# Optimization experiments

Hardware: AMD Instinct MI355X
Metric: run time of the kernel (lower is better)

## Reference

```python
"""One inference step of a 2-layer hybrid streaming encoder trunk (YOCO-style dual path).

Layer 0 (mixer A): pre-RMSNorm -> chunked gMLP spatial gating unit (128-position chunks,
  8 channel groups, each with its own 128x128 block-lower-triangular position-mixing matrix,
  chunk-causal at CHUNK=64) -> residual; pre-RMSNorm -> SwiGLU FFN -> residual.
Shared K/V: from the residual stream after the last A layer: RMSNorm -> single K/V projection
  (8 KV heads x 64) -> per-head RMSNorm on keys. Computed once, read by every B layer.
Layer 1 (mixer B): pre-RMSNorm -> own query projection (64 heads x 64) + per-head q RMSNorm,
  sliding-window GQA over the shared K/V, window = 2 whole chunks behind plus own chunk,
  learned per-head attention sinks, no positional encoding -> residual; SwiGLU FFN -> residual.

Inputs:
  x_prompt (BATCH, SEQ, D_MODEL)        first SEQ frames of BATCH new streams (positions 0..SEQ-1)
  x_sample (DEC_BATCH, DEC_SEQ, D_MODEL) next frames of DEC_BATCH running streams
                                        (positions PAST_LEN..PAST_LEN+DEC_SEQ-1)
  cache_k, cache_v (DEC_BATCH, WINDOW, N_KV_HEADS, HEAD_DIM)  shared K/V rows of positions
                                        PAST_LEN-WINDOW..PAST_LEN-1 (keys already q/k-normed)
  followed by all weights.
Outputs (tuple):
  y_prompt          (BATCH, SEQ, D_MODEL)
  y_sample          (DEC_BATCH, DEC_SEQ, D_MODEL)
  new_k_prompt      (BATCH, WINDOW, N_KV_HEADS, HEAD_DIM)   last WINDOW shared-key rows of the prompt
  new_v_prompt      (BATCH, WINDOW, N_KV_HEADS, HEAD_DIM)
  new_k_sample      (DEC_BATCH, DEC_SEQ, N_KV_HEADS, HEAD_DIM) shared-key rows of the new frames
  new_v_sample      (DEC_BATCH, DEC_SEQ, N_KV_HEADS, HEAD_DIM)
  new_sgu_v_sample  (N_A_LAYERS, DEC_BATCH, DEC_SEQ, SGU_WIDTH) normalised v rows of the new
                                        frames (first rows of a new 128-position SGU chunk)
"""
import jax, jax.numpy as jnp
from jax import lax

D_MODEL = 4096
BATCH = 2
SEQ = 4096
DEPTH = 2
DEC_BATCH = 8
DEC_SEQ = 32

CHUNK = 64
N_A_LAYERS = DEPTH // 2
N_B_LAYERS = DEPTH - N_A_LAYERS
SGU_CHUNK = 128
SGU_GROUPS = 8
SGU_WIDTH = D_MODEL
SGU_GROUP_WIDTH = SGU_WIDTH // SGU_GROUPS
HEAD_DIM = 64
N_HEADS = D_MODEL // HEAD_DIM
N_KV_HEADS = 8
GQA = N_HEADS // N_KV_HEADS
WINDOW = 128
WINDOW_CHUNKS = WINDOW // CHUNK
D_FF = ((8 * D_MODEL // 3 + 255) // 256) * 256
NEG = -1e30


def rmsnorm(x, g, eps=1e-6):
    xf = x.astype(jnp.float32)
    y = xf * lax.rsqrt(jnp.mean(xf * xf, axis=-1, keepdims=True) + eps)
    return (y * g.astype(jnp.float32)).astype(x.dtype)


def layernorm(x, g, b, eps=1e-5):
    xf = x.astype(jnp.float32)
    mu = jnp.mean(xf, axis=-1, keepdims=True)
    xc = xf - mu
    y = xc * lax.rsqrt(jnp.mean(xc * xc, axis=-1, keepdims=True) + eps)
    return (y * g.astype(jnp.float32) + b.astype(jnp.float32)).astype(x.dtype)


def swiglu(x, w_gate, w_up, w_down):
    return (jax.nn.silu(x @ w_gate) * (x @ w_up)) @ w_down


def chunk_causal_mask(n):
    idx = jnp.arange(n) // CHUNK
    return idx[:, None] >= idx[None, :]


def sgu_mixer(x, w_in, ln_g, ln_b, w_s, b_s, w_out, prompt):
    """u * (W_s v + b) within 128-position chunks, per channel group."""
    B, S, _ = x.shape
    u, v = jnp.split(jax.nn.gelu(x @ w_in, approximate=False), 2, axis=-1)
    v = layernorm(v, ln_g, ln_b)
    ws = jnp.where(chunk_causal_mask(SGU_CHUNK)[None], w_s, 0.0)
    if prompt:
        vb = v.reshape(B, S // SGU_CHUNK, SGU_CHUNK, SGU_GROUPS, SGU_GROUP_WIDTH)
        mixed = jnp.einsum('gij,bnjgc->bnigc', ws, vb) + b_s.T[:, :, None]
    else:
        vb = v.reshape(B, S, SGU_GROUPS, SGU_GROUP_WIDTH)
        mixed = jnp.einsum('gij,bjgc->bigc', ws[:, :S, :S], vb) + b_s[:, :S].T[:, :, None]
    mixed = mixed.reshape(B, S, SGU_WIDTH)
    return (u * mixed) @ w_out, v


def shared_kv(h, norm_kv, w_kv, k_norm):
    B, S, _ = h.shape
    kv = rmsnorm(h, norm_kv) @ w_kv
    k, v = jnp.split(kv, 2, axis=-1)
    k = rmsnorm(k.reshape(B, S, N_KV_HEADS, HEAD_DIM), k_norm)
    v = v.reshape(B, S, N_KV_HEADS, HEAD_DIM)
    return k, v


def sink_softmax(s, sinks):
    """softmax over keys plus one learned sink logit per head; sink column dropped."""
    col = jnp.broadcast_to(sinks.astype(jnp.float32).reshape(N_KV_HEADS, GQA, 1, 1),
                           s.shape[:-1] + (1,))
    return jax.nn.softmax(jnp.concatenate([s, col], axis=-1), axis=-1)[..., :-1]


def project_q(hn, w_q, q_norm):
    B, S, _ = hn.shape
    q = (hn @ w_q).reshape(B, S, N_KV_HEADS, GQA, HEAD_DIM)
    return rmsnorm(q, q_norm)


def swa_prompt(hn, w_q, q_norm, sinks, w_o, k, v):
    B, S, _ = hn.shape
    nc = S // CHUNK
    nkb = (WINDOW_CHUNKS + 1) * CHUNK
    q = project_q(hn, w_q, q_norm).reshape(B, nc, CHUNK, N_KV_HEADS, GQA, HEAD_DIM)
    pad = ((0, 0), (WINDOW_CHUNKS * CHUNK, 0), (0, 0), (0, 0))
    kp = jnp.pad(k, pad).reshape(B, nc + WINDOW_CHUNKS, CHUNK, N_KV_HEADS, HEAD_DIM)
    vp = jnp.pad(v, pad).reshape(B, nc + WINDOW_CHUNKS, CHUNK, N_KV_HEADS, HEAD_DIM)
    kb = jnp.concatenate([kp[:, j:j + nc] for j in range(WINDOW_CHUNKS + 1)], axis=2)
    vb = jnp.concatenate([vp[:, j:j + nc] for j in range(WINDOW_CHUNKS + 1)], axis=2)
    s = jnp.einsum('bcqkgd,bcskd->bckgqs', q, kb,
                   preferred_element_type=jnp.float32) * (HEAD_DIM ** -0.5)
    valid = (jnp.arange(nc)[:, None] + jnp.arange(nkb)[None, :] // CHUNK - WINDOW_CHUNKS) >= 0
    s = jnp.where(valid[None, :, None, None, None, :], s, NEG)
    p = sink_softmax(s, sinks).astype(v.dtype)
    o = jnp.einsum('bckgqs,bcskd->bcqkgd', p, vb).reshape(B, S, N_HEADS * HEAD_DIM)
    return o @ w_o


def swa_sample(hn, w_q, q_norm, sinks, w_o, k_all, v_all):
    B, T, _ = hn.shape
    q = project_q(hn, w_q, q_norm)
    s = jnp.einsum('btkgd,bskd->bkgts', q, k_all,
                   preferred_element_type=jnp.float32) * (HEAD_DIM ** -0.5)
    p = sink_softmax(s, sinks).astype(v_all.dtype)
    o = jnp.einsum('bkgts,bskd->btkgd', p, v_all).reshape(B, T, N_HEADS * HEAD_DIM)
    return o @ w_o


def trunk(x, cache_k, cache_v, norm_a, w_sgu_in, sgu_ln_g, sgu_ln_b, w_sgu_s, b_sgu_s,
          w_sgu_out, norm_kv, w_kv, k_norm, norm_b, w_q, q_norm, sinks, w_o,
          norm_ffn, w_ffn_gate, w_ffn_up, w_ffn_down):
    prompt = cache_k is None
    h = x
    v_rows = []
    k = v = None
    for l in range(DEPTH):
        if l < N_A_LAYERS:
            a = l
            out, vr = sgu_mixer(rmsnorm(h, norm_a[a]), w_sgu_in[a], sgu_ln_g[a], sgu_ln_b[a],
                                w_sgu_s[a], b_sgu_s[a], w_sgu_out[a], prompt)
            h = h + out
            if not prompt:
                v_rows.append(vr)
        else:
            if l == N_A_LAYERS:
                k, v = shared_kv(h, norm_kv, w_kv, k_norm)
            b = l - N_A_LAYERS
            hn = rmsnorm(h, norm_b[b])
            if prompt:
                out = swa_prompt(hn, w_q[b], q_norm[b], sinks[b], w_o[b], k, v)
            else:
                k_all = jnp.concatenate([cache_k, k], axis=1)
                v_all = jnp.concatenate([cache_v, v], axis=1)
                out = swa_sample(hn, w_q[b], q_norm[b], sinks[b], w_o[b], k_all, v_all)
            h = h + out
        h = h + swiglu(rmsnorm(h, norm_ffn[l]), w_ffn_gate[l], w_ffn_up[l], w_ffn_down[l])
    return h, k, v, v_rows


def setup_inputs(seed: int = 0) -> dict:
    key = jax.random.key(seed)
    ks = jax.random.split(key, 32)
    f32 = jnp.float32

    def nrm(k, shape, scale):
        return jax.random.normal(k, shape, f32) * scale

    def gain(k, shape):
        return 1.0 + 0.02 * jax.random.normal(k, shape, f32)

    return {
        "x_prompt": nrm(ks[0], (BATCH, SEQ, D_MODEL), 1.0),
        "x_sample": nrm(ks[1], (DEC_BATCH, DEC_SEQ, D_MODEL), 1.0),
        "cache_k": nrm(ks[2], (DEC_BATCH, WINDOW, N_KV_HEADS, HEAD_DIM), 1.0),
        "cache_v": nrm(ks[3], (DEC_BATCH, WINDOW, N_KV_HEADS, HEAD_DIM), 1.0),
        "norm_a": gain(ks[4], (N_A_LAYERS, D_MODEL)),
        "w_sgu_in": nrm(ks[5], (N_A_LAYERS, D_MODEL, 2 * SGU_WIDTH), D_MODEL ** -0.5),
        "sgu_ln_g": gain(ks[6], (N_A_LAYERS, SGU_WIDTH)),
        "sgu_ln_b": nrm(ks[7], (N_A_LAYERS, SGU_WIDTH), 0.02),
        "w_sgu_s": nrm(ks[8], (N_A_LAYERS, SGU_GROUPS, SGU_CHUNK, SGU_CHUNK), SGU_CHUNK ** -0.5),
        "b_sgu_s": gain(ks[9], (N_A_LAYERS, SGU_GROUPS, SGU_CHUNK)),
        "w_sgu_out": nrm(ks[10], (N_A_LAYERS, SGU_WIDTH, D_MODEL), SGU_WIDTH ** -0.5),
        "norm_kv": gain(ks[11], (D_MODEL,)),
        "w_kv": nrm(ks[12], (D_MODEL, 2 * N_KV_HEADS * HEAD_DIM), D_MODEL ** -0.5),
        "k_norm": gain(ks[13], (HEAD_DIM,)),
        "norm_b": gain(ks[14], (N_B_LAYERS, D_MODEL)),
        "w_q": nrm(ks[15], (N_B_LAYERS, D_MODEL, N_HEADS * HEAD_DIM), D_MODEL ** -0.5),
        "q_norm": gain(ks[16], (N_B_LAYERS, HEAD_DIM)),
        "sinks": nrm(ks[17], (N_B_LAYERS, N_HEADS), 0.5),
        "w_o": nrm(ks[18], (N_B_LAYERS, N_HEADS * HEAD_DIM, D_MODEL), (N_HEADS * HEAD_DIM) ** -0.5),
        "norm_ffn": gain(ks[19], (DEPTH, D_MODEL)),
        "w_ffn_gate": nrm(ks[20], (DEPTH, D_MODEL, D_FF), D_MODEL ** -0.5),
        "w_ffn_up": nrm(ks[21], (DEPTH, D_MODEL, D_FF), D_MODEL ** -0.5),
        "w_ffn_down": nrm(ks[22], (DEPTH, D_FF, D_MODEL), D_FF ** -0.5),
    }


def reference(x_prompt, x_sample, cache_k, cache_v, norm_a, w_sgu_in, sgu_ln_g, sgu_ln_b,
              w_sgu_s, b_sgu_s, w_sgu_out, norm_kv, w_kv, k_norm, norm_b, w_q, q_norm,
              sinks, w_o, norm_ffn, w_ffn_gate, w_ffn_up, w_ffn_down):
    weights = (norm_a, w_sgu_in, sgu_ln_g, sgu_ln_b, w_sgu_s, b_sgu_s, w_sgu_out,
               norm_kv, w_kv, k_norm, norm_b, w_q, q_norm, sinks, w_o,
               norm_ffn, w_ffn_gate, w_ffn_up, w_ffn_down)
    y_prompt, k_p, v_p, _ = trunk(x_prompt, None, None, *weights)
    new_k_prompt = k_p[:, -WINDOW:]
    new_v_prompt = v_p[:, -WINDOW:]
    y_sample, new_k_sample, new_v_sample, v_rows = trunk(x_sample, cache_k, cache_v, *weights)
    new_sgu_v_sample = jnp.stack(v_rows, axis=0)
    return (y_prompt, y_sample, new_k_prompt, new_v_prompt, new_k_sample, new_v_sample,
            new_sgu_v_sample)
```

## Files before the change

kernel.hip:

```cpp
#include <hip/hip_runtime.h>
#include <cstdio>
#include <cstdint>
#define MK_ONE_LAUNCH 1
namespace pg8 {
#define PG8_LAS __attribute__((address_space(3)))
typedef unsigned short bf16_t;
typedef short bf16x8 __attribute__((ext_vector_type(8)));
typedef float f32x4 __attribute__((ext_vector_type(4)));
typedef unsigned u32x4 __attribute__((ext_vector_type(4)));
constexpr int BM = 256, BK = 64, HALF = 128, HTB = HALF * BK * 2  , STAGE_BYTES = 8 * HTB, NXCD = 8, WGM = 8;

__host__ __device__ __forceinline__ int lds_byte(int r, int c) { const int st = (r >> 4) * 2 + (c >> 5), rr = r & 15, cc = c & 31, ob = rr * 64 + cc * 2; return st * 1024 + (ob ^ (((ob >> 9) & 1) << 5)); }
__host__ __device__ __forceinline__ void stage_rc(int b, int& R, int& C) { const int st = b / 1024, sb = b % 1024, swz = sb ^ (((sb >> 9) & 1) << 5); R = (st >> 1) * 16 + swz / 64; C = (st & 1) * 32 + (swz % 64) / 2; }
__host__ __device__ __forceinline__ int perm32(int rho) { const int n = rho >> 4, i = rho & 15; return 8 * (i >> 2) + 4 * n + (i & 3); }

struct Unit { int pm, pn; };
struct Gemm { const bf16_t* A; const bf16_t* Bt; int M, N, K; };

struct StaticOrder {
    int nM, nN, nwg, G, c;
    __host__ __device__ void init(int M, int N, int G_, int c_) { nM = M / BM; nN = N / BM; nwg = nM * nN; G = G_; c = c_; }
    __host__ __device__ bool next(int i, Unit& u) const {
        const long L = (long)i * G + c; if (L >= nwg) return false;
        int wgid = (int)L; { const int q = nwg / NXCD, r = nwg % NXCD, xcd = wgid % NXCD, off = wgid / NXCD; wgid = (xcd < r ? xcd * (q + 1) : r * (q + 1) + (xcd - r) * q) + off; }
        const int nig = WGM * nN, gid = wgid / nig, fm = gid * WGM, gsz = (nM - fm) < WGM ? (nM - fm) : WGM;
        u.pm = fm + ((wgid % nig) % gsz); u.pn = (wgid % nig) / gsz; return true;
    }
    __device__ __forceinline__ void a_ready(const Unit&) const {}
    __device__ __forceinline__ void done(const Unit&) const {}
};

__device__ __forceinline__ unsigned cvt_pk_bf16(float lo, float hi) { unsigned r; asm volatile("v_cvt_pk_bf16_f32 %0, %1, %2" : "=v"(r) : "v"(lo), "v"(hi)); return r; }
typedef float f32x2 __attribute__((ext_vector_type(2)));
__device__ __forceinline__ f32x2 gelu_pk(f32x2 v) {
    const f32x2 av = __builtin_elementwise_abs(v), d = av * 0.2316418882f + 1.0f;
    f32x2 t; t.x = __builtin_amdgcn_rcpf(d.x); t.y = __builtin_amdgcn_rcpf(d.y);
    f32x2 q = t * 0.5307027145f + (-0.7265760135f); q = q * t + 0.7107068705f; q = q * t + (-0.142248368f); q = q * t + 0.127414796f; q = q * t;
    const f32x2 s = (v * v) * (-0.72134752044f);
    f32x2 e; e.x = __builtin_amdgcn_exp2f(s.x); e.y = __builtin_amdgcn_exp2f(s.y);
    const f32x2 m = v * (q * e), r = v - m;
    f32x2 o; o.x = v.x < 0.f ? m.x : r.x; o.y = v.y < 0.f ? m.y : r.y; return o;
}


struct SplitOrder : StaticOrder {
    int nblk; int nhalf;
    __device__ bool next(int i, Unit& u) const {
        if (c >= nblk) return false;
        const long L = (long)i * nblk + c; if (L >= nwg) return false;
        int wgid = (int)L; { const int q = nwg / NXCD, r = nwg % NXCD, xcd = wgid % NXCD, off = wgid / NXCD; wgid = (xcd < r ? xcd * (q + 1) : r * (q + 1) + (xcd - r) * q) + off; }
        const int nig = WGM * nN, gid = wgid / nig, fm = gid * WGM, gsz = (nM - fm) < WGM ? (nM - fm) : WGM;
        u.pm = fm + ((wgid % nig) % gsz); u.pn = (wgid % nig) / gsz; if (nhalf) u.pn = (u.pn & 1) * nhalf + (u.pn >> 1); return true;
    }
};
struct PanelOrder : StaticOrder {
    __device__ bool next(int i, Unit& u) const {
        if (G != 256 || nM != 32 || nN != 16) return StaticOrder::next(i, u);
        if (i >= 2) return false;
        const int x = c & 7, j = c >> 3;
        u.pm = 4 * x + 2 * i + (j & 1); u.pn = j >> 1; return true;
    }
};
struct ExtOrder : StaticOrder {
    int nextra;
    __device__ bool next(int i, Unit& u) const {
        const long L = (long)i * G + c;
        if (L < nwg) return StaticOrder::next(i, u);
        if (L < nwg + nextra) { u.pm = 32; u.pn = (int)(L - nwg); return true; }
        return false;
    }
};
typedef unsigned long long u64;
constexpr float FIX_SCALE = 16777216.0f, FIX_INV = 1.0f / 16777216.0f;
__device__ __forceinline__ u64 f2fixu(float v) { return (u64)(v * FIX_SCALE); }
__device__ __forceinline__ u64 f2fixs(float v) { return (u64)(long long)(v * FIX_SCALE); }
__device__ __forceinline__ void fix_add(u64* p, u64 v) { (void)__hip_atomic_fetch_add(p, v, __ATOMIC_RELAXED, __HIP_MEMORY_SCOPE_AGENT); }
__device__ __forceinline__ float rstd_of(const u64* ssq, int row) { return rsqrtf((float)ssq[row] * (FIX_INV * (1.0f / 4096.0f)) + 1e-6f); }
__device__ __forceinline__ float sum4(const f32x4& v) { return (v[0] + v[1]) + (v[2] + v[3]); }
__device__ __forceinline__ float ssq4(const f32x4& v) { return (v[0] * v[0] + v[1] * v[1]) + (v[2] * v[2] + v[3] * v[3]); }
__device__ __forceinline__ u32x4 pack8(const f32x4& a, const f32x4& b) { u32x4 w; w.x = cvt_pk_bf16(a[0], a[1]); w.y = cvt_pk_bf16(a[2], a[3]); w.z = cvt_pk_bf16(b[0], b[1]); w.w = cvt_pk_bf16(b[2], b[3]); return w; }

struct EpiSguIn {
    static constexpr bool PERM = true, AFTER_DRAIN = false;
    bf16_t* UV; const u64* ssq; u64* lnsum; u64* lnssq;
    __device__ __forceinline__ void operator()(const f32x4 (&acc)[2][2][4][2], const Unit& u, int wr, int wc, int fr, int fq) const {
        const int row0 = u.pm * BM + wr * 64 + fr, col0 = u.pn * BM + wc * 32 + 8 * fq;
        const bool isv = u.pn >= 16;
        float rs[2][4];
#pragma unroll
        for (int ai = 0; ai < 2; ++ai)
#pragma unroll
            for (int m = 0; m < 4; ++m) rs[ai][m] = rstd_of(ssq, row0 + ai * HALF + m * 16);
#pragma unroll
        for (int ai = 0; ai < 2; ++ai)
#pragma unroll
            for (int m = 0; m < 4; ++m) {
                const int row = row0 + ai * HALF + m * 16;
                float s1 = 0.f, s2 = 0.f;
                bf16_t* rowp = UV + (size_t)row * 8192 + col0;
#pragma unroll
                for (int bj = 0; bj < 2; ++bj) {
                    f32x4 v0 = acc[ai][bj][m][0] * rs[ai][m], v1 = acc[ai][bj][m][1] * rs[ai][m];
                    if (isv) {
                        const f32x2 a = gelu_pk((f32x2){v0[0], v0[1]}), b = gelu_pk((f32x2){v0[2], v0[3]}), c = gelu_pk((f32x2){v1[0], v1[1]}), d = gelu_pk((f32x2){v1[2], v1[3]});
                        v0 = (f32x4){a.x, a.y, b.x, b.y}; v1 = (f32x4){c.x, c.y, d.x, d.y};
                        s1 += sum4(v0) + sum4(v1); s2 += ssq4(v0) + ssq4(v1); }
                    *(u32x4*)(rowp + bj * HALF) = pack8(v0, v1);
                }
                if (isv) {
                    s1 += __shfl_xor(s1, 16); s1 += __shfl_xor(s1, 32); s2 += __shfl_xor(s2, 16); s2 += __shfl_xor(s2, 32);
                    if (fq == 0) { fix_add(lnsum + row, f2fixs(s1)); fix_add(lnssq + row, f2fixu(s2)); }
                }
            }
    }
    static constexpr bool TAIL_SPLIT = false;
    __device__ __forceinline__ void tail(int row, int cg, int pn, int q, f32x4 v0, f32x4 v1) const {
        const int col = pn * BM + (cg >> 2) * HALF + q * 32 + 8 * (cg & 3);
        const float rs = rstd_of(ssq, row);
        v0 = v0 * rs; v1 = v1 * rs;
        if (pn >= 16) { const f32x2 a = gelu_pk((f32x2){v0[0], v0[1]}), b = gelu_pk((f32x2){v0[2], v0[3]}), c = gelu_pk((f32x2){v1[0], v1[1]}), d = gelu_pk((f32x2){v1[2], v1[3]});
            v0 = (f32x4){a.x, a.y, b.x, b.y}; v1 = (f32x4){c.x, c.y, d.x, d.y}; }
        *(u32x4*)(UV + (size_t)row * 8192 + col) = pack8(v0, v1);
        if (pn >= 16) {
            float s1 = sum4(v0) + sum4(v1), s2 = ssq4(v0) + ssq4(v1);
            s1 += __shfl_xor(s1, 1); s1 += __shfl_xor(s1, 2); s1 += __shfl_xor(s1, 4); s2 += __shfl_xor(s2, 1); s2 += __shfl_xor(s2, 2); s2 += __shfl_xor(s2, 4);
            if (cg == 0) { fix_add(lnsum + row, f2fixs(s1)); fix_add(lnssq + row, f2fixu(s2)); }
        }
    }
};
template <bool RES_F32, bool XBOUT, bool OUT_F32> struct EpiRes {
    static constexpr bool PERM = true, AFTER_DRAIN = false;
    const float* res; const float* res_hi; float* out; bf16_t* XB; u64* ssq_out;
    __device__ __forceinline__ static f32x4 lo4(const u32x4& w) { return (f32x4){__builtin_bit_cast(float, w.x << 16), __builtin_bit_cast(float, w.x & 0xffff0000u), __builtin_bit_cast(float, w.y << 16), __builtin_bit_cast(float, w.y & 0xffff0000u)}; }
    __device__ __forceinline__ static f32x4 hi4(const u32x4& w) { return (f32x4){__builtin_bit_cast(float, w.z << 16), __builtin_bit_cast(float, w.z & 0xffff0000u), __builtin_bit_cast(float, w.w << 16), __builtin_bit_cast(float, w.w & 0xffff0000u)}; }
    __device__ __forceinline__ void operator()(const f32x4 (&acc)[2][2][4][2], const Unit& u, int wr, int wc, int fr, int fq) const {
        const int row0 = u.pm * BM + wr * 64 + fr, col0 = u.pn * BM + wc * 32 + 8 * fq;
        const float* rbase = u.pm < 32 ? res : res_hi;
#pragma unroll
        for (int ai = 0; ai < 2; ++ai) {
            f32x4 r[4][2][2];
#pragma unroll
            for (int m = 0; m < 4; ++m) { const size_t off = (size_t)(row0 + ai * HALF + m * 16) * 4096 + col0;
#pragma unroll
                for (int bj = 0; bj < 2; ++bj) {
                    if (RES_F32) { r[m][bj][0] = *(const f32x4*)(rbase + off + bj * HALF); r[m][bj][1] = *(const f32x4*)(rbase + off + bj * HALF + 4); }
                    else { const u32x4 w = *(const u32x4*)(XB + off + bj * HALF); r[m][bj][0] = lo4(w); r[m][bj][1] = hi4(w); } } }
#pragma unroll
            for (int m = 0; m < 4; ++m) { const int row = row0 + ai * HALF + m * 16; const size_t off = (size_t)row * 4096 + col0; float ss = 0.f;
#pragma unroll
                for (int bj = 0; bj < 2; ++bj) { const f32x4 o0 = r[m][bj][0] + acc[ai][bj][m][0], o1 = r[m][bj][1] + acc[ai][bj][m][1];
                    if (OUT_F32) { *(f32x4*)(out + off + bj * HALF) = o0; *(f32x4*)(out + off + bj * HALF + 4) = o1; }
                    if (XBOUT) { *(u32x4*)(XB + off + bj * HALF) = pack8(o0, o1); ss += ssq4(o0) + ssq4(o1); } }
                if (XBOUT) { ss += __shfl_xor(ss, 16); ss += __shfl_xor(ss, 32); if (fq == 0) fix_add(ssq_out + row, f2fixu(ss)); } }
            asm volatile("" ::: "memory");
        }
    }
    static constexpr bool TAIL_SPLIT = false;
    __device__ __forceinline__ void tail(int row, int cg, int pn, int q, f32x4 v0, f32x4 v1) const {
        const size_t off = (size_t)row * 4096 + pn * BM + (cg >> 2) * HALF + q * 32 + 8 * (cg & 3);
        f32x4 r0, r1;
        if (RES_F32) { r0 = *(const f32x4*)(res_hi + off); r1 = *(const f32x4*)(res_hi + off + 4); }
        else { const u32x4 w = *(const u32x4*)(XB + off); r0 = lo4(w); r1 = hi4(w); }
        const f32x4 o0 = r0 + v0, o1 = r1 + v1;
        if (OUT_F32) { *(f32x4*)(out + off) = o0; *(f32x4*)(out + off + 4) = o1; }
        if (XBOUT) {
            *(u32x4*)(XB + off) = pack8(o0, o1);
            float ss = ssq4(o0) + ssq4(o1); ss += __shfl_xor(ss, 1); ss += __shfl_xor(ss, 2); ss += __shfl_xor(ss, 4);
            if (cg == 0) fix_add(ssq_out + row, f2fixu(ss));
        }
    }
};
struct EpiSwiglu {
    static constexpr bool PERM = true, AFTER_DRAIN = false;
    bf16_t* ACT; const u64* ssq;
    __device__ __forceinline__ void operator()(const f32x4 (&acc)[2][2][4][2], const Unit& u, int wr, int wc, int fr, int fq) const {
        const int row0 = u.pm * BM + wr * 64 + fr, col0 = u.pn * HALF + wc * 32 + 8 * fq;
        float rs[2][4];
#pragma unroll
        for (int ai = 0; ai < 2; ++ai)
#pragma unroll
            for (int m = 0; m < 4; ++m) rs[ai][m] = rstd_of(ssq, row0 + ai * HALF + m * 16);
#pragma unroll
        for (int ai = 0; ai < 2; ++ai)
#pragma unroll
            for (int m = 0; m < 4; ++m) {
                const int row = row0 + ai * HALF + m * 16; f32x4 o[2];
#pragma unroll
                for (int n = 0; n < 2; ++n) { const f32x4 g = acc[ai][0][m][n] * rs[ai][m], up = acc[ai][1][m][n] * rs[ai][m];
#pragma unroll
                    for (int j = 0; j < 4; ++j) o[n][j] = g[j] * __builtin_amdgcn_rcpf(1.0f + __builtin_amdgcn_exp2f(-1.44269504f * g[j])) * up[j]; }
                *(u32x4*)(ACT + (size_t)row * 11008 + col0) = pack8(o[0], o[1]);
            }
    }
    static constexpr bool TAIL_SPLIT = true;
    __device__ __forceinline__ void tail(int row, int cg, int pn, int q, f32x4 g, f32x4 up) const {
        const float rs = rstd_of(ssq, row);
        g = g * rs; up = up * rs; f32x4 o;
#pragma unroll
        for (int j = 0; j < 4; ++j) o[j] = g[j] * __builtin_amdgcn_rcpf(1.0f + __builtin_amdgcn_exp2f(-1.44269504f * g[j])) * up[j];
        typedef unsigned u32x2t __attribute__((ext_vector_type(2)));
        u32x2t w; w.x = cvt_pk_bf16(o[0], o[1]); w.y = cvt_pk_bf16(o[2], o[3]);
        *(u32x2t*)(ACT + (size_t)row * 11008 + pn * HALF + q * 32 + 4 * cg) = w;
    }
};
constexpr size_t OUT_KP = 34603008, OUT_VP = 34734080, OUT_KS = 34865152, OUT_VS = 34996224, OUT_SGUV = 35127296;
struct EpiQKV {
    static constexpr bool PERM = true, AFTER_DRAIN = false;
    bf16_t *KB, *VB, *QB; float* out; const u64* ssq; const float* kg; const float* qg;
    __device__ __forceinline__ void operator()(const f32x4 (&acc)[2][2][4][2], const Unit& u, int wr, int wc, int fr, int fq) const {
        const int row0 = u.pm * BM + wr * 64 + fr;
        const bool isk = u.pn < 2, isq = u.pn >= 4, isv = !isk && !isq;
        const int hidx = (isk ? u.pn : (isq ? u.pn - 4 : u.pn - 2)) * 4 + wc;
        bf16_t* const kvb = isk ? KB : VB; const size_t o_s = isk ? OUT_KS : OUT_VS, o_p = isk ? OUT_KP : OUT_VP;
        const float* gp = (u.pn < 2) ? kg : qg;
        f32x4 gv[2][2];
#pragma unroll
        for (int bj = 0; bj < 2; ++bj)
#pragma unroll
            for (int n = 0; n < 2; ++n) gv[bj][n] = *(const f32x4*)(gp + 32 * bj + 8 * fq + 4 * n);
        const float gs = isq ? 0.125f : 1.0f;
        float rs[2][4];
#pragma unroll
        for (int ai = 0; ai < 2; ++ai)
#pragma unroll
            for (int m = 0; m < 4; ++m) rs[ai][m] = rstd_of(ssq, row0 + ai * HALF + m * 16);
#pragma unroll
        for (int ai = 0; ai < 2; ++ai)
#pragma unroll
            for (int m = 0; m < 4; ++m) {
                const int row = row0 + ai * HALF + m * 16;
                f32x4 t[2][2]; float ss = 0.f;
#pragma unroll
                for (int bj = 0; bj < 2; ++bj)
#pragma unroll
                    for (int n = 0; n < 2; ++n) { t[bj][n] = acc[ai][bj][m][n] * rs[ai][m]; ss += ssq4(t[bj][n]); }
                if (!isv) {
                    ss += __shfl_xor(ss, 16); ss += __shfl_xor(ss, 32);
                    const float r = rsqrtf(ss * (1.0f / 64.0f) + 1e-6f) * gs;
#pragma unroll
                    for (int bj = 0; bj < 2; ++bj)
#pragma unroll
                        for (int n = 0; n < 2; ++n) t[bj][n] = t[bj][n] * r * gv[bj][n];
                }
                if (isq) {
                    bf16_t* p = QB + (size_t)row * 4096 + hidx * 64 + 8 * fq;
#pragma unroll
                    for (int bj = 0; bj < 2; ++bj) *(u32x4*)(p + 32 * bj) = pack8(t[bj][0], t[bj][1]);
                } else {
                    const int kr = row < 8192 ? row : 8192 + 160 * ((row - 8192) >> 5) + 128 + ((row - 8192) & 31);
                    bf16_t* p = kvb + (size_t)kr * 512 + hidx * 64 + 8 * fq;
#pragma unroll
                    for (int bj = 0; bj < 2; ++bj) *(u32x4*)(p + 32 * bj) = pack8(t[bj][0], t[bj][1]);
                    float* op = nullptr;
                    if (row >= 8192) op = out + o_s + (size_t)(row - 8192) * 512 + hidx * 64 + 8 * fq;
                    else { const int tt = row & 4095; if (tt >= 3968) op = out + o_p + (size_t)((row >> 12) * 128 + tt - 3968) * 512 + hidx * 64 + 8 * fq; }
                    if (op) {
#pragma unroll
                        for (int bj = 0; bj < 2; ++bj) { *(f32x4*)(op + 32 * bj) = t[bj][0]; *(f32x4*)(op + 32 * bj + 4) = t[bj][1]; }
                    }
                }
            }
    }
    static constexpr bool TAIL_SPLIT = false;
    __device__ __forceinline__ void tail(int row, int cg, int pn, int q, f32x4 v0, f32x4 v1) const {
        const bool isk = pn < 2, isq = pn >= 4, isv = !isk && !isq;
        const int hidx = (isk ? pn : (isq ? pn - 4 : pn - 2)) * 4 + q;
        const float rs = rstd_of(ssq, row);
        v0 = v0 * rs; v1 = v1 * rs;
        if (!isv) {
            const float* gp = isk ? kg : qg;
            const f32x4 g0 = *(const f32x4*)(gp + 8 * cg), g1 = *(const f32x4*)(gp + 8 * cg + 4);
            float ss = ssq4(v0) + ssq4(v1); ss += __shfl_xor(ss, 1); ss += __shfl_xor(ss, 2); ss += __shfl_xor(ss, 4);
            const float r = rsqrtf(ss * (1.0f / 64.0f) + 1e-6f) * (isq ? 0.125f : 1.0f);
            v0 = v0 * r * g0; v1 = v1 * r * g1;
        }
        if (isq) { *(u32x4*)(QB + (size_t)row * 4096 + hidx * 64 + 8 * cg) = pack8(v0, v1); }
        else {
            const int kr = 8192 + 160 * ((row - 8192) >> 5) + 128 + ((row - 8192) & 31);
            *(u32x4*)((isk ? KB : VB) + (size_t)kr * 512 + hidx * 64 + 8 * cg) = pack8(v0, v1);
            float* op = out + (isk ? OUT_KS : OUT_VS) + (size_t)(row - 8192) * 512 + hidx * 64 + 8 * cg;
            *(f32x4*)op = v0; *(f32x4*)(op + 4) = v1;
        }
    }
};
template <class Epi, class Sched, bool ALIGN_EPI = false, bool SP2 = false>
__device__ __forceinline__ void gemm_phase(PG8_LAS unsigned char* lds, const Gemm g, const Sched& S, const Epi& E) {
    const int tid = threadIdx.x, wid = __builtin_amdgcn_readfirstlane(tid >> 6), lane = tid & 63, wr = wid >> 2, wc = wid & 3, fr = lane & 15, fq = lane >> 4;
    const int K = g.K, nt = K / BK;
    unsigned voffA[2], voffB[2];
#pragma unroll
    for (int i = 0; i < 2; ++i) { int R, C; stage_rc(tid * 16 + i * 8192, R, C); const int Rb = Epi::PERM ? ((R & ~31) + perm32(R & 31)) : R;
        voffA[i] = (unsigned)(R * K + C) * 2u; voffB[i] = (unsigned)(Rb * K + C) * 2u; }
    const size_t kstep = (size_t)(BK * 2);
    const size_t hstep = (size_t)HALF * K * 2;
    const size_t tstep = 2 * hstep;
    const unsigned ldsw = (unsigned)wid * 1024u;
    const int aoff = lds_byte(wr * 64 + fr, fq * 8), boff = lds_byte(wc * 32 + fr, fq * 8);
#define PG8_SA(b, h) (((b) * 2 + (h)) * HTB)
#define PG8_SB(b, h) ((4 + (b) * 2 + (h)) * HTB)
#define PG8_STAGE(bufoff, gbase, voff) do { _Pragma("unroll") for (int _i = 0; _i < 2; ++_i) \
        __builtin_amdgcn_global_load_lds((const unsigned*)((const char*)(gbase) + (voff)[_i]), (PG8_LAS unsigned*)(lds + (bufoff) + ldsw + _i * 8192), 16, 0, 0); } while (0)
#define PG8_LDA(dst, b, h) do { _Pragma("unroll") for (int m = 0; m < 4; ++m) _Pragma("unroll") for (int k = 0; k < 2; ++k) dst[m][k] = *(const PG8_LAS bf16x8*)(lds + PG8_SA(b, h) + aoff + m * 2048 + k * 1024); } while (0)
#define PG8_LDB(dst, b, h) do { _Pragma("unroll") for (int n = 0; n < 2; ++n) _Pragma("unroll") for (int k = 0; k < 2; ++k) dst[n][k] = *(const PG8_LAS bf16x8*)(lds + PG8_SB(b, h) + boff + n * 2048 + k * 1024); } while (0)
#define PG8_MMA(ai, bj, At, Bt) do { __builtin_amdgcn_s_setprio(1); _Pragma("unroll") for (int m = 0; m < 4; ++m) _Pragma("unroll") for (int n = 0; n < 2; ++n) _Pragma("unroll") for (int k = 0; k < 2; ++k) \
        acc[ai][bj][m][n] = __builtin_amdgcn_mfma_f32_16x16x32_bf16(Bt[n][k], At[m][k], acc[ai][bj][m][n], 0, 0, 0); __builtin_amdgcn_s_setprio(0); } while (0)
#define PG8_WAIT_V(n) asm volatile("s_waitcnt vmcnt(" #n ")" ::: "memory")
#define PG8_WAIT_L(n) asm volatile("s_waitcnt lgkmcnt(" #n ")" ::: "memory")
#define PG8_BAR __builtin_amdgcn_s_barrier()
#define PG8_SCHED __builtin_amdgcn_sched_barrier(0)
    Unit cur, nxt; int ui = 0;
    if (!S.next(0, cur)) return;
    f32x4 acc[2][2][4][2];
#pragma unroll
    for (int a = 0; a < 2; ++a)
#pragma unroll
        for (int b = 0; b < 2; ++b)
#pragma unroll
            for (int m = 0; m < 4; ++m)
#pragma unroll
                for (int n = 0; n < 2; ++n) acc[a][b][m][n] = (f32x4){0.f, 0.f, 0.f, 0.f};
    bf16x8 At[4][2], B0[2][2], B1[2][2];
    const char* cA = (const char*)g.A + (size_t)cur.pm * tstep; const char* cB = (const char*)g.Bt + (size_t)cur.pn * tstep;
    S.a_ready(cur);
    if constexpr (SP2) {
        PG8_STAGE(PG8_SB(0, 0), cB, voffB); PG8_STAGE(PG8_SB(0, 1), cB + hstep, voffB); PG8_STAGE(PG8_SA(0, 0), cA, voffA); PG8_STAGE(PG8_SA(0, 1), cA + hstep, voffA);
        if (wr == 1) PG8_BAR;
        PG8_WAIT_V(2); PG8_BAR;
        PG8_STAGE(PG8_SB(1, 0), cB + kstep, voffB); PG8_STAGE(PG8_SA(1, 0), cA + kstep, voffA); PG8_STAGE(PG8_SB(1, 1), cB + hstep + kstep, voffB);
        PG8_WAIT_V(6); PG8_BAR;
    } else {
        PG8_STAGE(PG8_SB(0, 0), cB, voffB); PG8_STAGE(PG8_SA(0, 0), cA, voffA); PG8_STAGE(PG8_SB(0, 1), cB + hstep, voffB); PG8_STAGE(PG8_SA(0, 1), cA + hstep, voffA);
        if (wr == 1) PG8_BAR;
        PG8_WAIT_V(4); PG8_BAR;
        PG8_STAGE(PG8_SB(1, 0), cB + kstep, voffB); PG8_STAGE(PG8_SA(1, 0), cA + kstep, voffA); PG8_STAGE(PG8_SB(1, 1), cB + hstep + kstep, voffB);
        PG8_WAIT_V(6); PG8_BAR;
    }
    for (;;) {
        const bool has_next = S.next(ui + 1, nxt);
        const char* nA = has_next ? (const char*)g.A + (size_t)nxt.pm * tstep : cA; const char* nB = has_next ? (const char*)g.Bt + (size_t)nxt.pn * tstep : cB;
        for (int t = 0; t < nt; t += 2) {
            const bool last = (t == nt - 2);
            const char* a1 = cA + (size_t)(t + 1) * kstep;
            const char* a2 = last ? nA : cA + (size_t)(t + 2) * kstep; const char* b2 = last ? nB : cB + (size_t)(t + 2) * kstep;
            const char* a3 = a2 + kstep; const char* b3 = b2 + kstep;
            if (last && has_next) S.a_ready(nxt);
            if constexpr (SP2) {
            PG8_LDB(B0, 0, 0); PG8_LDB(B1, 0, 1); PG8_SCHED; PG8_LDA(At, 0, 0); PG8_STAGE(PG8_SA(1, 1), a1 + hstep, voffA);
            PG8_WAIT_V(8); PG8_WAIT_L(0); PG8_BAR; PG8_MMA(0, 0, At, B0); PG8_MMA(0, 1, At, B1); PG8_BAR; PG8_SCHED;
            PG8_LDA(At, 0, 1); PG8_STAGE(PG8_SB(0, 0), b2, voffB); PG8_STAGE(PG8_SB(0, 1), b2 + hstep, voffB); PG8_STAGE(PG8_SA(0, 0), a2, voffA);
            PG8_WAIT_V(8); PG8_WAIT_L(0); PG8_BAR; PG8_MMA(1, 0, At, B0); PG8_MMA(1, 1, At, B1); PG8_BAR; PG8_SCHED;
            PG8_LDB(B0, 1, 0); PG8_LDB(B1, 1, 1); PG8_SCHED; PG8_LDA(At, 1, 0); PG8_STAGE(PG8_SA(0, 1), a2 + hstep, voffA);
            PG8_WAIT_V(8); PG8_WAIT_L(0); PG8_BAR; PG8_MMA(0, 0, At, B0); PG8_MMA(0, 1, At, B1); PG8_BAR; PG8_SCHED;
            PG8_LDA(At, 1, 1); PG8_STAGE(PG8_SB(1, 0), b3, voffB); PG8_STAGE(PG8_SB(1, 1), b3 + hstep, voffB); PG8_STAGE(PG8_SA(1, 0), a3, voffA);
            PG8_WAIT_V(8); PG8_WAIT_L(0); PG8_BAR; PG8_MMA(1, 0, At, B0); PG8_MMA(1, 1, At, B1); PG8_BAR; PG8_SCHED;
            } else {
            PG8_LDB(B0, 0, 0); PG8_SCHED; PG8_LDA(At, 0, 0); PG8_STAGE(PG8_SA(1, 1), a1 + hstep, voffA);
            PG8_WAIT_L(8); PG8_BAR; PG8_WAIT_L(0); PG8_MMA(0, 0, At, B0); PG8_BAR; PG8_SCHED;
            PG8_LDB(B1, 0, 1); PG8_STAGE(PG8_SB(0, 0), b2, voffB);
            PG8_BAR; PG8_WAIT_L(0); PG8_MMA(0, 1, At, B1); PG8_BAR;
            PG8_LDA(At, 0, 1); PG8_STAGE(PG8_SA(0, 0), a2, voffA);
            PG8_BAR; PG8_WAIT_L(0); PG8_MMA(1, 0, At, B0); PG8_BAR; PG8_SCHED;
            PG8_STAGE(PG8_SB(0, 1), b2 + hstep, voffB);
            PG8_WAIT_V(6); PG8_BAR; PG8_MMA(1, 1, At, B1); PG8_BAR;
            PG8_LDB(B0, 1, 0); PG8_SCHED; PG8_LDA(At, 1, 0); PG8_STAGE(PG8_SA(0, 1), a2 + hstep, voffA);
            PG8_WAIT_L(8); PG8_BAR; PG8_WAIT_L(0); PG8_MMA(0, 0, At, B0); PG8_BAR; PG8_SCHED;
            PG8_LDB(B1, 1, 1); PG8_STAGE(PG8_SB(1, 0), b3, voffB);
            PG8_BAR; PG8_WAIT_L(0); PG8_MMA(0, 1, At, B1); PG8_BAR;
            PG8_LDA(At, 1, 1); PG8_STAGE(PG8_SA(1, 0), a3, voffA);
            PG8_BAR; PG8_WAIT_L(0); PG8_MMA(1, 0, At, B0); PG8_BAR; PG8_SCHED;
            PG8_STAGE(PG8_SB(1, 1), b3 + hstep, voffB);
            PG8_WAIT_V(6); PG8_BAR; PG8_MMA(1, 1, At, B1); PG8_BAR;
            }
        }
        if constexpr (ALIGN_EPI) { if (wr == 0) PG8_BAR; }
        if constexpr (!Epi::AFTER_DRAIN) { E(acc, cur, wr, wc, fr, fq); S.done(cur); }
        if (!has_next) break;
#pragma unroll
        for (int a = 0; a < 2; ++a)
#pragma unroll
            for (int b = 0; b < 2; ++b)
#pragma unroll
                for (int m = 0; m < 4; ++m)
#pragma unroll
                    for (int n = 0; n < 2; ++n) acc[a][b][m][n] = (f32x4){0.f, 0.f, 0.f, 0.f};
        cur = nxt; cA = nA; cB = nB; ++ui;
        if constexpr (ALIGN_EPI) { if (wr == 1) PG8_BAR; }
    }
    PG8_WAIT_V(0);
    if constexpr (!ALIGN_EPI) { if (wr == 0) PG8_BAR; }
    PG8_BAR;
    if constexpr (Epi::AFTER_DRAIN) { E.fused(acc, cur, wr, wc, fr, fq, lds, wid, lane); S.done(cur); }
#undef PG8_SA
#undef PG8_SB
#undef PG8_STAGE
#undef PG8_LDA
#undef PG8_LDB
#undef PG8_MMA
#undef PG8_WAIT_V
#undef PG8_WAIT_L
#undef PG8_BAR
#undef PG8_SCHED
}
}

#ifndef PG8_SP2
#define PG8_SP2 true
#endif
#ifndef PG8_ALIGN
#define PG8_ALIGN true
#endif
#ifndef MK_ONE_LAUNCH
#define MK_ONE_LAUNCH 1
#endif
constexpr int NWAVES = 8, NPHASES = 11;
constexpr int D = 4096, MP = 8192, MS = 256, M = MP + MS, DFF = 11008, NGU = 2 * DFF, NQKV = 5120, NSGU = 8192;
constexpr int KV_ROWS = 8192 + 8 * 160;
constexpr size_t MiB = 1u << 20;
constexpr size_t WS_CTL = 0, CTL_ZERO_BYTES = 1 * MiB;
constexpr int CW_BAR = 4096, CW_Q = 8192;
constexpr size_t ST_OFF = 65536, ST_STRIDE = 67584;
static_assert(ST_STRIDE == (size_t)M * 8 && ST_OFF + 6 * ST_STRIDE <= CTL_ZERO_BYTES, "stat arrays inside the memset region");
constexpr size_t WS_WSB = 1 * MiB;
constexpr size_t WS_W1T = 2 * MiB, WS_W2T = 66 * MiB, WS_WGU0 = 98 * MiB, WS_WD0 = 270 * MiB, WS_WQKV = 356 * MiB, WS_WOT = 396 * MiB, WS_WGU1 = 428 * MiB, WS_WD1 = 600 * MiB;
constexpr size_t WS_XB = 686 * MiB, WS_H = 752 * MiB, WS_ACT = 884 * MiB, WS_ZQ = 1062 * MiB, WS_O = 1128 * MiB, WS_KB = 1194 * MiB, WS_VB = 1204 * MiB, WS_END = 1214 * MiB;
static_assert(WS_W1T + (size_t)NSGU * D * 2 <= WS_W2T && WS_W2T + (size_t)D * D * 2 <= WS_WGU0 && WS_WGU0 + (size_t)NGU * D * 2 <= WS_WD0 && WS_WD0 + (size_t)D * DFF * 2 <= WS_WQKV &&
              WS_WQKV + (size_t)NQKV * D * 2 <= WS_WOT && WS_WOT + (size_t)D * D * 2 <= WS_WGU1 && WS_WGU1 + (size_t)NGU * D * 2 <= WS_WD1 && WS_WD1 + (size_t)D * DFF * 2 <= WS_XB, "weight map");
static_assert(WS_XB + (size_t)M * D * 2 <= WS_H && WS_H + (size_t)M * D * 4 <= WS_ACT && WS_ACT + (size_t)M * DFF * 2 <= WS_ZQ && WS_ACT + (size_t)M * NSGU * 2 <= WS_ZQ &&
              WS_ZQ + (size_t)M * D * 2 <= WS_O && WS_O + (size_t)M * D * 2 <= WS_KB && WS_KB + (size_t)KV_ROWS * 512 * 2 <= WS_VB && WS_VB + (size_t)KV_ROWS * 512 * 2 <= WS_END, "activation map");
constexpr int SCR_BYTES = 139264;
constexpr int LDSCTL_OFF = SCR_BYTES, MISC_OFF = LDSCTL_OFF + 320;
constexpr int LDS_BYTES = 147456;
static_assert(MISC_OFF + 128 <= LDS_BYTES && pg8::STAGE_BYTES <= SCR_BYTES, "LDS map");

#define GAS __attribute__((address_space(1)))
#define LAS __attribute__((address_space(3)))
typedef unsigned short bf16;
typedef unsigned v4u __attribute__((ext_vector_type(4)));
typedef unsigned v2u __attribute__((ext_vector_type(2)));
typedef float f32x4 __attribute__((ext_vector_type(4)));
typedef short bf16x8 __attribute__((ext_vector_type(8)));
typedef unsigned long long u64;
#define LDS_WAIT() asm volatile("s_waitcnt lgkmcnt(0)" ::: "memory")
#define VM_WAIT() asm volatile("s_waitcnt vmcnt(0)" ::: "memory")
__device__ __forceinline__ unsigned f2bf(float f) { unsigned u = __builtin_bit_cast(unsigned, f); return (u + 0x7fffu + ((u >> 16) & 1u)) >> 16; }
typedef float f32x2_t __attribute__((ext_vector_type(2)));
typedef __bf16 bf16x2_t __attribute__((ext_vector_type(2)));
__device__ __forceinline__ unsigned pk2(float lo, float hi) { const f32x2_t v = {lo, hi}; const bf16x2_t b = __builtin_convertvector(v, bf16x2_t); return __builtin_bit_cast(unsigned, b); }
__device__ __forceinline__ float bflo(unsigned w) { return __builtin_bit_cast(float, w << 16); }
__device__ __forceinline__ float bfhi(unsigned w) { return __builtin_bit_cast(float, w & 0xffff0000u); }

#define XB_TMO      128
#define XB_XCNT(j)  (256  + 64 * (j))
#define XB_XSUB(j)  (1280 + 64 * (j))
#define XB_XGEN(j)  (2304 + 64 * (j))
#define XB_TOP      3328
#define XB_TOPGEN   3392
#define XCD_BAR_WORDS 3456
#define XB_SPIN_CAP (1u << 18)

__device__ __forceinline__ unsigned xb_ld(unsigned* p)              { return __hip_atomic_load(p, __ATOMIC_RELAXED, __HIP_MEMORY_SCOPE_AGENT); }
__device__ __forceinline__ unsigned xb_add(unsigned* p, unsigned v) { return __hip_atomic_fetch_add(p, v, __ATOMIC_RELAXED, __HIP_MEMORY_SCOPE_AGENT); }
__device__ __forceinline__ unsigned xb_xcc_id() { return (unsigned)__builtin_amdgcn_s_getreg((3 << 11) | 20) & 0xFu; }
#define XB_SPIN(cond, bar) do { unsigned _sp = 0; while (cond) { __builtin_amdgcn_s_sleep(1); \
    if ((++_sp & 255u) == 0u) { if (xb_ld(&(bar)[XB_TMO])) break; if (_sp > XB_SPIN_CAP) { atomicAdd(&(bar)[XB_TMO], 1u); break; } } } } while (0)

struct XcdBarrier {
    unsigned* bar; unsigned x;
    volatile LAS unsigned* st;
};

__device__ __forceinline__ XcdBarrier xcd_barrier_post(unsigned* bar, volatile LAS unsigned* st) {
    XcdBarrier b; b.bar = bar; b.x = xb_xcc_id(); b.st = st;
    if (threadIdx.x == 0) (void)xb_add(&bar[XB_XCNT(b.x)], 1u);
    return b;
}
__device__ __forceinline__ void xcd_barrier_complete(unsigned* bar, unsigned x, unsigned& nloc, unsigned& nx) {
    const unsigned G = gridDim.x * gridDim.y * gridDim.z;
    unsigned sum, cnt, mine, sp = 0u;
    for (;;) {
        sum = 0u; cnt = 0u; mine = 0u;
#pragma unroll
        for (unsigned j = 0; j < 16; ++j) { const unsigned c = xb_ld(&bar[XB_XCNT(j)]); sum += c; cnt += (c > 0u) ? 1u : 0u; mine = (j == x) ? c : mine; }
        if (sum == G) break;
        __builtin_amdgcn_s_sleep(1);
        if ((++sp & 255u) == 0u) { if (xb_ld(&bar[XB_TMO])) break; if (sp > XB_SPIN_CAP) { atomicAdd(&bar[XB_TMO], 1u); break; } }
    }
    nloc = mine > 0u ? mine : 1u; nx = cnt > 0u ? cnt : 1u;
}

__device__ __forceinline__ void xcd_barrier(const XcdBarrier& b) {
    asm volatile("s_waitcnt vmcnt(0)" ::: "memory");
    __syncthreads();
    if (threadIdx.x == 0) {
        unsigned* bar = b.bar;
        __builtin_amdgcn_s_waitcnt(0);
        unsigned nloc = b.st[0], nx = b.st[1];
        if (nloc == 0u) { xcd_barrier_complete(bar, b.x, nloc, nx); b.st[0] = nloc; b.st[1] = nx; }
        const unsigned old = xb_add(&bar[XB_XSUB(b.x)], 1u);
        const unsigned gen = old / nloc;
        if (old + 1u == (gen + 1u) * nloc) {
            __builtin_amdgcn_fence(__ATOMIC_RELEASE, "agent");
            asm volatile("s_waitcnt vmcnt(0)" ::: "memory");
            const unsigned og = xb_add(&bar[XB_TOP], 1u);
            const unsigned tg = og / nx;
            if (og + 1u == (tg + 1u) * nx) xb_add(&bar[XB_TOPGEN], 1u);
            else XB_SPIN(xb_ld(&bar[XB_TOPGEN]) == tg, bar);
            __builtin_amdgcn_fence(__ATOMIC_ACQUIRE, "agent");
            xb_add(&bar[XB_XGEN(b.x)], 1u);
            asm volatile("s_waitcnt vmcnt(0)" ::: "memory");
        } else {
            XB_SPIN(xb_ld(&bar[XB_XGEN(b.x)]) == gen, bar);
            __builtin_amdgcn_fence(__ATOMIC_ACQUIRE, "agent");
            asm volatile("s_waitcnt vmcnt(0)" ::: "memory");
        }
    }
    __syncthreads();
}


using pg8::FIX_INV;
__device__ __forceinline__ float wave_sum(float v) {
#pragma unroll
    for (int o = 1; o < 64; o <<= 1) v += __shfl_xor(v, o);
    return v;
}
__device__ __forceinline__ int maprow(int map, int n) {
    const int r12 = ((n >> 7) << 8) + (n & 127) + (map == 2 ? 128 : 0);
    const int r3 = (n & ~255) + (((n >> 5) & 1) << 7) + (((n >> 6) & 3) << 5) + (n & 31);
    return map == 0 ? n : (map == 3 ? r3 : r12);
}
struct TItem { const float* W; const float* gain; bf16* WT; int K, N, map, coff, k0, n0; };
struct TRegs { f32x4 v[16]; f32x4 g0, g1; };
__device__ __forceinline__ void titem_load(const TItem& t, TRegs& R, const float* dummy, int lane) {
    const float* p = t.W + (size_t)(t.k0 + (lane >> 4)) * t.N + t.n0 + 4 * (lane & 15);
#pragma unroll
    for (int i = 0; i < 16; ++i) R.v[i] = __builtin_nontemporal_load((const f32x4*)(p + (size_t)(4 * i) * t.N));
    const float* gp = (t.gain ? t.gain + t.k0 : dummy + (t.k0 & 4095)) + 8 * (lane & 7);
    R.g0 = *(const f32x4*)gp; R.g1 = *(const f32x4*)(gp + 4);
}
__device__ __forceinline__ void titem_lds_write(const TRegs& R, LAS float* scr, int lane) {
#pragma unroll
    for (int i = 0; i < 16; ++i) { const int kk = 4 * i + (lane >> 4), c4 = (lane & 15) ^ (((kk >> 3) & 3) << 1); *(LAS f32x4*)(scr + kk * 64 + 4 * c4) = R.v[i]; }
}
__device__ __forceinline__ void titem_emit(const TItem& t, f32x4 g0, f32x4 g1, LAS float* scr, int lane) {
    LDS_WAIT(); asm volatile("" ::: "memory");
    const int c = lane & 7, nn = lane >> 3;
    const bool hg = t.gain != nullptr; const f32x4 one = {1.f, 1.f, 1.f, 1.f};
    g0 = hg ? g0 : one; g1 = hg ? g1 : one;
    const int sw = (c & 3) << 1;
#pragma unroll
    for (int j = 0; j < 8; ++j) { const int n = 8 * j + nn; const LAS float* sp = scr + (8 * c) * 64 + ((((n >> 2) ^ sw) << 2) | (n & 3));
        v4u o; o.x = pk2(sp[0 * 64] * g0.x, sp[1 * 64] * g0.y); o.y = pk2(sp[2 * 64] * g0.z, sp[3 * 64] * g0.w); o.z = pk2(sp[4 * 64] * g1.x, sp[5 * 64] * g1.y); o.w = pk2(sp[6 * 64] * g1.z, sp[7 * 64] * g1.w);
        __builtin_nontemporal_store(o, (GAS v4u*)(t.WT + (size_t)maprow(t.map, t.n0 + n + t.coff) * t.K + t.k0 + 8 * c)); }
    LDS_WAIT(); asm volatile("" ::: "memory");
}
struct Args { const float* in[23]; float* out; unsigned char* ws; int ph_lo, ph_hi; };
constexpr int P0_ITEMS_A = 64 * 128;
constexpr int P0_ITEMS_ALL = 64 * 128 + 64 * 64 + 2 * 64 * 172 + 172 * 64 + 64 * 16 + 64 * 64 + 64 * 64 + 2 * 64 * 172 + 172 * 64;
__device__ __forceinline__ void p0_prologue(const Args& a, unsigned char* ws, LAS unsigned char* lds, int gw, int NGW, int it_lo, int it_hi, int misc, int wave, int lane) {
    LAS float* scr = (LAS float*)(lds + wave * 16384);
    constexpr int IT_1 = 64 * 128, IT_SQ = 64 * 64, IT_G = 64 * 172, IT_D = 172 * 64, IT_KV = 64 * 16;
    constexpr int NITEMS = IT_1 + IT_SQ + 2 * IT_G + IT_D + IT_KV + IT_SQ + IT_SQ + 2 * IT_G + IT_D;
    auto describe = [&](int it) -> TItem {
        TItem t; int r = it; t.gain = nullptr; t.K = 4096; t.N = 4096; t.map = 0; t.coff = 0;
        if (r < IT_1) { t.W = a.in[5]; t.gain = a.in[4]; t.WT = (bf16*)(ws + WS_W1T); t.N = 8192; }
        else if ((r -= IT_1) < IT_SQ) { t.W = a.in[10]; t.WT = (bf16*)(ws + WS_W2T); }
        else if ((r -= IT_SQ) < IT_G) { t.W = a.in[20]; t.gain = a.in[19]; t.WT = (bf16*)(ws + WS_WGU0); t.N = DFF; t.map = 1; }
        else if ((r -= IT_G) < IT_G) { t.W = a.in[21]; t.gain = a.in[19]; t.WT = (bf16*)(ws + WS_WGU0); t.N = DFF; t.map = 2; }
        else if ((r -= IT_G) < IT_D) { t.W = a.in[22]; t.WT = (bf16*)(ws + WS_WD0); t.K = DFF; }
        else if ((r -= IT_D) < IT_KV) { t.W = a.in[12]; t.gain = a.in[11]; t.WT = (bf16*)(ws + WS_WQKV); t.N = 1024; t.map = 3; }
        else if ((r -= IT_KV) < IT_SQ) { t.W = a.in[15]; t.gain = a.in[14]; t.WT = (bf16*)(ws + WS_WQKV); t.map = 3; t.coff = 1024; }
        else if ((r -= IT_SQ) < IT_SQ) { t.W = a.in[18]; t.WT = (bf16*)(ws + WS_WOT); }
        else if ((r -= IT_SQ) < IT_G) { t.W = a.in[20] + (size_t)D * DFF; t.gain = a.in[19] + D; t.WT = (bf16*)(ws + WS_WGU1); t.N = DFF; t.map = 1; }
        else if ((r -= IT_G) < IT_G) { t.W = a.in[21] + (size_t)D * DFF; t.gain = a.in[19] + D; t.WT = (bf16*)(ws + WS_WGU1); t.N = DFF; t.map = 2; }
        else { r -= IT_G; t.W = a.in[22] + (size_t)D * DFF; t.WT = (bf16*)(ws + WS_WD1); t.K = DFF; }
        const int nblk = t.N >> 6, kb = r / nblk; t.k0 = 64 * kb; t.n0 = 64 * (r - kb * nblk);
        return t;
    };
    static_assert(NITEMS == P0_ITEMS_ALL && IT_1 == P0_ITEMS_A, "item counts");
    if (it_lo + gw < it_hi) {
        const int first = it_lo + gw, last = first + ((it_hi - 1 - first) / NGW) * NGW, count = (last - first) / NGW + 1;
        TRegs ra, rb; const float* dummy = a.in[4];
        TItem ta = describe(first), tb = describe(first + NGW <= last ? first + NGW : last);
        titem_load(ta, ra, dummy, lane); titem_load(tb, rb, dummy, lane);
        for (int j = 0; j < count; j += 2) {
            const int i2 = first + (j + 2) * NGW, i3 = first + (j + 3) * NGW;
            const TItem tc = describe(i2 <= last ? i2 : last), td = describe(i3 <= last ? i3 : last);
            { titem_lds_write(ra, scr, lane); const f32x4 g0 = ra.g0, g1 = ra.g1; titem_load(tc, ra, dummy, lane); titem_emit(ta, g0, g1, scr, lane); }
            { titem_lds_write(rb, scr, lane); const f32x4 g0 = rb.g0, g1 = rb.g1; titem_load(td, rb, dummy, lane); titem_emit(tb, g0, g1, scr, lane); }
            ta = tc; tb = td;
        }
        asm volatile("s_waitcnt vmcnt(0)" ::: "memory");
    }
    if (!misc) return;
    bf16* XB = (bf16*)(ws + WS_XB); u64* ssq_x = (u64*)(ws + ST_OFF);
    for (int m = gw; m < M; m += NGW) {
        const float* xrow = m < MP ? a.in[0] + (size_t)m * D : a.in[1] + (size_t)(m - MP) * D;
        const GAS f32x4* xr = (const GAS f32x4*)xrow + lane; GAS v2u* o8 = (GAS v2u*)(XB + (size_t)m * D) + lane; float ss = 0.f;
#pragma unroll 4
        for (int j = 0; j < 16; ++j) { const f32x4 v = xr[64 * j]; ss += (v.x * v.x + v.y * v.y) + (v.z * v.z + v.w * v.w); v2u o; o.x = pk2(v.x, v.y); o.y = pk2(v.z, v.w); o8[64 * j] = o; }
        ss = wave_sum(ss);
        if (lane == 0) ssq_x[m] = (u64)(ss * pg8::FIX_SCALE);
    }
    const int gt = gw * 64 + lane, NT = NGW * 64;
    bf16* KB = (bf16*)(ws + WS_KB); bf16* VB = (bf16*)(ws + WS_VB); bf16* WSB = (bf16*)(ws + WS_WSB);
    for (int i = gt; i < 65536; i += NT) {
        const int e = i * 8, b = e >> 16, t = (e >> 9) & 127, c = e & 511; const size_t dst = (size_t)(8192 + 160 * b + t) * 512 + c;
        { const f32x4 v0 = *(const f32x4*)(a.in[2] + e), v1 = *(const f32x4*)(a.in[2] + e + 4); v4u o; o.x = pk2(v0.x, v0.y); o.y = pk2(v0.z, v0.w); o.z = pk2(v1.x, v1.y); o.w = pk2(v1.z, v1.w); *(v4u*)(KB + dst) = o; }
        { const f32x4 v0 = *(const f32x4*)(a.in[3] + e), v1 = *(const f32x4*)(a.in[3] + e + 4); v4u o; o.x = pk2(v0.x, v0.y); o.y = pk2(v0.z, v0.w); o.z = pk2(v1.x, v1.y); o.w = pk2(v1.z, v1.w); *(v4u*)(VB + dst) = o; }
    }
    for (int i = gt; i < 16384; i += NT) {
        const int e = i * 8, ii = (e >> 7) & 127, j = e & 127; const bool keep = (ii >> 6) >= (j >> 6);
        const f32x4 v0 = *(const f32x4*)(a.in[8] + e), v1 = *(const f32x4*)(a.in[8] + e + 4); v4u o = {0u, 0u, 0u, 0u};
        if (keep) { o.x = pk2(v0.x, v0.y); o.y = pk2(v0.z, v0.w); o.z = pk2(v1.x, v1.y); o.w = pk2(v1.z, v1.w); }
        *(v4u*)(WSB + e) = o;
    }
}

__device__ __forceinline__ void sgu_phase(LAS unsigned char* lds, const bf16* UV, const bf16* WSB, const u64* lnsum, const u64* lnssq, const float* ln_g, const float* ln_b,
                                          const float* b_s, bf16* Z, float* out_sguv, int wave, int lane) {
    const int fr = lane & 15, fq = lane >> 4;
    LAS unsigned char* img = lds + wave * 17408;
    for (int uidx = blockIdx.x; uidx < 576; uidx += gridDim.x) {
        const bool samp = uidx >= 512;
        const int g = uidx & 7, chunk = samp ? ((uidx - 512) >> 3) : (uidx >> 3);
        const int row_base = samp ? MP + 32 * chunk : 128 * chunk, nrows = samp ? 32 : 128;
        const int cw = 512 * g + 64 * wave;
        {
            const int cp = lane & 7, c = cw + 8 * cp;
            const f32x4 g0 = *(const f32x4*)(ln_g + c), g1 = *(const f32x4*)(ln_g + c + 4), b0 = *(const f32x4*)(ln_b + c), b1 = *(const f32x4*)(ln_b + c + 4);
            for (int it = 0; it < nrows / 8; ++it) {
                const int j = it * 8 + (lane >> 3), row = row_base + j;
                const v4u raw = *(const v4u*)(UV + (size_t)row * NSGU + D + c);
                const float mean = (float)(long long)lnsum[row] * (FIX_INV / 4096.0f), ex2 = (float)lnssq[row] * (FIX_INV / 4096.0f);
                const float rstd = rsqrtf(fmaxf(ex2 - mean * mean, 0.f) + 1e-5f);
                f32x4 x0 = {bflo(raw.x), bfhi(raw.x), bflo(raw.y), bfhi(raw.y)}, x1 = {bflo(raw.z), bfhi(raw.z), bflo(raw.w), bfhi(raw.w)};
                x0 = (x0 - mean) * rstd * g0 + b0; x1 = (x1 - mean) * rstd * g1 + b1;
                if (samp) { float* op = out_sguv + (size_t)(row - MP) * D + c; *(f32x4*)op = x0; *(f32x4*)(op + 4) = x1; }
                LAS unsigned short* wp = (LAS unsigned short*)(img + (8 * cp) * 272 + j * 2);
#pragma unroll
                for (int i = 0; i < 4; ++i) { wp[i * 136] = (unsigned short)f2bf(x0[i]); wp[(4 + i) * 136] = (unsigned short)f2bf(x1[i]); }
            }
        }
        LDS_WAIT(); asm volatile("" ::: "memory");
        const int nmt = nrows >> 4, kmax = nrows >> 5;
        bf16x8 bfr[4][4];
#pragma unroll
        for (int nt = 0; nt < 4; ++nt)
#pragma unroll
            for (int ks = 0; ks < 4; ++ks) bfr[nt][ks] = (ks < kmax) ? *(const LAS bf16x8*)(img + (16 * nt + fr) * 272 + (32 * ks + 8 * fq) * 2) : (bf16x8){0, 0, 0, 0, 0, 0, 0, 0};
        const bf16* Wg = WSB + g * 16384;
        for (int mt = 0; mt < nmt; ++mt) {
            bf16x8 af[4];
#pragma unroll
            for (int ks = 0; ks < 4; ++ks) af[ks] = (ks < kmax) ? *(const bf16x8*)(Wg + (16 * mt + fr) * 128 + 32 * ks + 8 * fq) : (bf16x8){0, 0, 0, 0, 0, 0, 0, 0};
            f32x4 acc[4];
#pragma unroll
            for (int nt = 0; nt < 4; ++nt) acc[nt] = (f32x4){0.f, 0.f, 0.f, 0.f};
#pragma unroll
            for (int ks = 0; ks < 4; ++ks)
                if (ks < kmax) {
#pragma unroll
                    for (int nt = 0; nt < 4; ++nt) acc[nt] = __builtin_amdgcn_mfma_f32_16x16x32_bf16(bfr[nt][ks], af[ks], acc[nt], 0, 0, 0);
                }
            const int i = 16 * mt + fr; const float bias = b_s[g * 128 + i]; const size_t ro = (size_t)(row_base + i);
#pragma unroll
            for (int nt = 0; nt < 4; ++nt) {
                const int c = cw + 16 * nt + 4 * fq; const v2u uu = *(const v2u*)(UV + ro * NSGU + c);
                f32x4 z = {bflo(uu.x), bfhi(uu.x), bflo(uu.y), bfhi(uu.y)};
                { const pg8::f32x2 ga = pg8::gelu_pk((pg8::f32x2){z[0], z[1]}), gb = pg8::gelu_pk((pg8::f32x2){z[2], z[3]}); z = (f32x4){ga.x, ga.y, gb.x, gb.y}; }
                z = z * (acc[nt] + bias);
                v2u o; o.x = pk2(z[0], z[1]); o.y = pk2(z[2], z[3]); *(v2u*)(Z + ro * D + c) = o;
            }
        }
        LDS_WAIT(); asm volatile("" ::: "memory");
    }
}

__device__ __forceinline__ void attn_phase(LAS unsigned char* lds, const bf16* Q, const bf16* KB, const bf16* VB, const float* sinks, bf16* O, int tid, int wave, int lane) {
    const int fr = lane & 15, fq = lane >> 4;
    LAS unsigned char* Ks = lds; LAS unsigned char* Vt = lds + 27648;
    constexpr float LOG2E = 1.4426950408889634f;
    for (int uidx = blockIdx.x; uidx < 1088; uidx += gridDim.x) {
        int kvh, qbase, kbase, klo, khi, nmt;
        if (uidx < 1024) { kvh = uidx & 7; const int bc = uidx >> 3, c = bc & 63; qbase = bc * 64; kbase = qbase - 128; klo = c >= 2 ? 0 : (2 - c) * 64; khi = 192; nmt = 4; }
        else { const int s = uidx - 1024; kvh = s & 7; const int b = s >> 3; qbase = MP + 32 * b; kbase = MP + 160 * b; klo = 0; khi = 160; nmt = 2; }
        __syncthreads();
#pragma unroll
        for (int it = 0; it < 3; ++it) {
            const int p = tid + 512 * it, key = p >> 3, ch = p & 7;
            v4u kk = {0u, 0u, 0u, 0u}, vv = {0u, 0u, 0u, 0u};
            if (key >= klo && key < khi) { const size_t off = (size_t)(kbase + key) * 512 + kvh * 64 + ch * 8; kk = *(const v4u*)(KB + off); vv = *(const v4u*)(VB + off); }
            *(LAS v4u*)(Ks + key * 144 + ch * 16) = kk;
            LAS unsigned short* vp = (LAS unsigned short*)(Vt + (ch * 8) * 392 + key * 2);
            vp[0 * 196] = (unsigned short)(vv.x & 0xffffu); vp[1 * 196] = (unsigned short)(vv.x >> 16); vp[2 * 196] = (unsigned short)(vv.y & 0xffffu); vp[3 * 196] = (unsigned short)(vv.y >> 16);
            vp[4 * 196] = (unsigned short)(vv.z & 0xffffu); vp[5 * 196] = (unsigned short)(vv.z >> 16); vp[6 * 196] = (unsigned short)(vv.w & 0xffffu); vp[7 * 196] = (unsigned short)(vv.w >> 16);
        }
        __syncthreads();
        const int head = kvh * 8 + wave; const float sink = sinks[head];
        for (int mt = 0; mt < nmt; ++mt) {
            const int qrow = qbase + 16 * mt + fr;
            const bf16* qp = Q + (size_t)qrow * D + head * 64 + 8 * fq;
            const bf16x8 q0 = *(const bf16x8*)qp, q1 = *(const bf16x8*)(qp + 32);
            f32x4 s[12]; float mx = sink;
#pragma unroll
            for (int nt = 0; nt < 12; ++nt) {
                const LAS unsigned char* kp = Ks + (16 * nt + fr) * 144 + fq * 16;
                const bf16x8 k0 = *(const LAS bf16x8*)kp, k1 = *(const LAS bf16x8*)(kp + 64);
                f32x4 a = {0.f, 0.f, 0.f, 0.f};
                a = __builtin_amdgcn_mfma_f32_16x16x32_bf16(k0, q0, a, 0, 0, 0);
                a = __builtin_amdgcn_mfma_f32_16x16x32_bf16(k1, q1, a, 0, 0, 0);
                if (16 * nt < klo || 16 * nt >= khi) a = (f32x4){-1e30f, -1e30f, -1e30f, -1e30f};
                s[nt] = a; mx = fmaxf(mx, fmaxf(fmaxf(a[0], a[1]), fmaxf(a[2], a[3])));
            }
            mx = fmaxf(mx, __shfl_xor(mx, 16)); mx = fmaxf(mx, __shfl_xor(mx, 32));
            float l = 0.f;
#pragma unroll
            for (int nt = 0; nt < 12; ++nt) {
#pragma unroll
                for (int i = 0; i < 4; ++i) { const float e = __builtin_amdgcn_exp2f((s[nt][i] - mx) * LOG2E); s[nt][i] = e; l += e; }
            }
            l += __shfl_xor(l, 16); l += __shfl_xor(l, 32); l += __builtin_amdgcn_exp2f((sink - mx) * LOG2E);
            f32x4 o[4];
#pragma unroll
            for (int dt = 0; dt < 4; ++dt) o[dt] = (f32x4){0.f, 0.f, 0.f, 0.f};
#pragma unroll
            for (int s6 = 0; s6 < 6; ++s6) {
                const pg8::u32x4 pw = pg8::pack8(s[2 * s6], s[2 * s6 + 1]); const bf16x8 pf = __builtin_bit_cast(bf16x8, pw);
#pragma unroll
                for (int dt = 0; dt < 4; ++dt) {
                    const LAS unsigned char* vp = Vt + (16 * dt + fr) * 392 + (32 * s6 + 4 * fq) * 2;
                    const v2u lo = *(const LAS v2u*)vp, hi = *(const LAS v2u*)(vp + 32);
                    const v4u vw = {lo.x, lo.y, hi.x, hi.y};
                    o[dt] = __builtin_amdgcn_mfma_f32_16x16x32_bf16(__builtin_bit_cast(bf16x8, vw), pf, o[dt], 0, 0, 0);
                }
            }
            const float inv = 1.0f / l; bf16* op = O + (size_t)qrow * D + head * 64 + 4 * fq;
#pragma unroll
            for (int dt = 0; dt < 4; ++dt) { v2u w; w.x = pg8::cvt_pk_bf16(o[dt][0] * inv, o[dt][1] * inv); w.y = pg8::cvt_pk_bf16(o[dt][2] * inv, o[dt][3] * inv); *(v2u*)(op + 16 * dt) = w; }
        }
    }
}

template <class Epi>
__device__ __forceinline__ void tail_phase(LAS unsigned char* lds, const bf16* A, const bf16* Bt, int K, int nN, int pn_off, unsigned* qhead, const Epi& E, int tid, int wave, int lane) {
    constexpr int PITCH = 528, OPB = 64 * PITCH, BUFB = 2 * OPB;
    const int fr = lane & 15, fq = lane >> 4;
    const int nc = K >> 8;
    LAS float* part = (LAS float*)(lds + wave * 17408);
    const int row_l = tid >> 3, cg = tid & 7;
    const int colA = Epi::TAIL_SPLIT ? 4 * cg : 8 * cg, colB = Epi::TAIL_SPLIT ? 32 + 4 * cg : 8 * cg + 4;
    const int lr = tid >> 5, lc = tid & 31;
    volatile LAS unsigned* tick = (volatile LAS unsigned*)(lds + MISC_OFF + 64);
    const int cnt = nN * 2;
    int xq = (int)(xb_xcc_id() & 7u), tries = 0;
    unsigned nextj = 0u;
    if (tid == 0) nextj = __hip_atomic_fetch_add(qhead + 16 * xq, 1u, __ATOMIC_RELAXED, __HIP_MEMORY_SCOPE_AGENT);
    for (;;) {
        if (tid == 0) tick[0] = nextj;
        __syncthreads();
        const int j = (int)tick[0];
        __syncthreads();
        if (j >= cnt) { if (++tries == 8) break; xq = (xq + 1) & 7; if (tid == 0) nextj = __hip_atomic_fetch_add(qhead + 16 * xq, 1u, __ATOMIC_RELAXED, __HIP_MEMORY_SCOPE_AGENT); continue; }
        tries = 0;
        if (tid == 0) nextj = __hip_atomic_fetch_add(qhead + 16 * xq, 1u, __ATOMIC_RELAXED, __HIP_MEMORY_SCOPE_AGENT);
        const int p = ((8 * (j >> 2) + xq) << 2) + (j & 3) + 16 * pn_off;
        const int rq = p & 3, q = (p >> 2) & 3, pn = p >> 4;
        pg8::f32x4 acc[4][4];
#pragma unroll
        for (int nb = 0; nb < 4; ++nb)
#pragma unroll
            for (int mb = 0; mb < 4; ++mb) acc[nb][mb] = (pg8::f32x4){0.f, 0.f, 0.f, 0.f};
        const bf16* ag = A + (size_t)(MP + 64 * rq + lr) * K + 8 * lc;
        const bf16* bg = Bt + (size_t)(256 * pn + 32 * q + (lr & 31)) * K + 8 * lc;
        v4u a0[4], b0[4], a1[4], b1[4];
#define TL_LOAD(ra, rb, c) do { const int cc_ = (c) < nc ? (c) : nc - 1; const size_t ko_ = (size_t)256 * cc_; _Pragma("unroll") for (int i = 0; i < 4; ++i) { \
            ra[i] = *(const v4u*)(ag + (size_t)(16 * i) * K + ko_); rb[i] = *(const v4u*)(bg + (size_t)(16 * (i & 1) + 128 * (i >> 1)) * K + ko_); } } while (0)
#define TL_WRITE(ra, rb, b) do { LAS unsigned char* d_ = lds + (b) * BUFB + lr * PITCH + lc * 16; _Pragma("unroll") for (int i = 0; i < 4; ++i) { \
            *(LAS v4u*)(d_ + 16 * i * PITCH) = ra[i]; *(LAS v4u*)(d_ + OPB + 16 * i * PITCH) = rb[i]; } } while (0)
#define TL_BAR() do { asm volatile("s_waitcnt lgkmcnt(0)" ::: "memory"); __builtin_amdgcn_s_barrier(); asm volatile("" ::: "memory"); } while (0)
#define TL_STEP(c, la, lb, wa, wb) do { TL_LOAD(la, lb, (c) + 2); TL_BAR(); \
            const LAS unsigned char* fb = lds + ((c) & 1) * BUFB + fr * PITCH + (32 * wave + 8 * fq) * 2; bf16x8 fa[4], fbv[4]; \
            _Pragma("unroll") for (int i = 0; i < 4; ++i) { fa[i] = *(const LAS bf16x8*)(fb + 16 * i * PITCH); fbv[i] = *(const LAS bf16x8*)(fb + OPB + 16 * i * PITCH); } \
            _Pragma("unroll") for (int nb = 0; nb < 4; ++nb) _Pragma("unroll") for (int mb = 0; mb < 4; ++mb) acc[nb][mb] = __builtin_amdgcn_mfma_f32_16x16x32_bf16(fbv[nb], fa[mb], acc[nb][mb], 0, 0, 0); \
            TL_WRITE(wa, wb, ((c) + 1) & 1); } while (0)
        TL_LOAD(a0, b0, 0); TL_LOAD(a1, b1, 1); TL_WRITE(a0, b0, 0);
        int c = 0;
        for (; c + 1 < nc; c += 2) { TL_STEP(c, a0, b0, a1, b1); TL_STEP(c + 1, a1, b1, a0, b0); }
        if (c < nc) TL_STEP(c, a0, b0, a1, b1);
#undef TL_STEP
#undef TL_BAR
#undef TL_LOAD
#undef TL_WRITE
        asm volatile("s_waitcnt vmcnt(0)" ::: "memory"); __syncthreads();
#pragma unroll
        for (int nb = 0; nb < 4; ++nb)
#pragma unroll
            for (int mb = 0; mb < 4; ++mb) *(LAS pg8::f32x4*)(part + (16 * mb + fr) * 68 + 16 * nb + 4 * fq) = acc[nb][mb];
        __syncthreads();
        pg8::f32x4 v0 = {0.f, 0.f, 0.f, 0.f}, v1 = {0.f, 0.f, 0.f, 0.f};
#pragma unroll
        for (int w = 0; w < 8; ++w) { const LAS float* t = (const LAS float*)(lds + w * 17408) + row_l * 68; v0 += *(const LAS pg8::f32x4*)(t + colA); v1 += *(const LAS pg8::f32x4*)(t + colB); }
        E.tail(MP + 64 * rq + row_l, cg, pn, q, v0, v1);
        __syncthreads();
    }
}

#ifndef NCONV
#define NCONV 80
#endif
#ifndef SAMPLE_MAIN_GU
#define SAMPLE_MAIN_GU 64
#endif
__global__ void __launch_bounds__(NWAVES * 64, 2) yoco_fwd(Args args) {
    extern __shared__ __attribute__((aligned(16))) unsigned char lds_raw[];
    LAS unsigned char* lds = (LAS unsigned char*)lds_raw;
    const int tid = threadIdx.x, lane = tid & 63, wave = __builtin_amdgcn_readfirstlane(tid >> 6);
    const int G = gridDim.x, bx = blockIdx.x, vcu = (G % 8 == 0) ? (bx % 8) * (G / 8) + bx / 8 : bx;
    unsigned char* ws = args.ws;
    for (int u = tid; u < (LDS_BYTES - LDSCTL_OFF) / 4; u += NWAVES * 64) ((LAS unsigned*)(lds + LDSCTL_OFF))[u] = 0u;
    __syncthreads();
    volatile LAS unsigned* MISC = (volatile LAS unsigned*)(lds + MISC_OFF);
    XcdBarrier bar; bar.bar = (unsigned*)ws + CW_BAR; bar.x = 0; bar.st = nullptr;
    if (MK_ONE_LAUNCH) bar = xcd_barrier_post((unsigned*)ws + CW_BAR, MISC + 8);
    const int lo = args.ph_lo, hi = args.ph_hi;
#define IN(k) (lo <= (k) && (k) < hi)
#define SEAM(k) do { if (MK_ONE_LAUNCH && IN((k) + 1)) xcd_barrier(bar); } while (0)
    bf16* const W1T = (bf16*)(ws + WS_W1T); bf16* const W2T = (bf16*)(ws + WS_W2T); bf16* const WGU0 = (bf16*)(ws + WS_WGU0); bf16* const WD0 = (bf16*)(ws + WS_WD0);
    bf16* const WQKV = (bf16*)(ws + WS_WQKV); bf16* const WOT = (bf16*)(ws + WS_WOT); bf16* const WGU1 = (bf16*)(ws + WS_WGU1); bf16* const WD1 = (bf16*)(ws + WS_WD1);
    bf16* const XB = (bf16*)(ws + WS_XB); bf16* const ACT = (bf16*)(ws + WS_ACT); bf16* const UV = (bf16*)(ws + WS_ACT);
    bf16* const ZQ = (bf16*)(ws + WS_ZQ); bf16* const OB = (bf16*)(ws + WS_O); bf16* const KB = (bf16*)(ws + WS_KB); bf16* const VB = (bf16*)(ws + WS_VB); bf16* const WSB = (bf16*)(ws + WS_WSB);
    unsigned* const qheads = (unsigned*)ws + CW_Q;
    u64* const ssq_x = (u64*)(ws + ST_OFF); u64* const lnsum = (u64*)(ws + ST_OFF + ST_STRIDE); u64* const lnssq = (u64*)(ws + ST_OFF + 2 * ST_STRIDE);
    u64* const ssq_h1 = (u64*)(ws + ST_OFF + 3 * ST_STRIDE); u64* const ssq_h2 = (u64*)(ws + ST_OFF + 4 * ST_STRIDE); u64* const ssq_h3 = (u64*)(ws + ST_OFF + 5 * ST_STRIDE);

    const bool split = (G == 256) && (NCONV > 0);
    const int nconv = split ? NCONV : 0, ncomp = G - nconv;
    if (IN(0)) { p0_prologue(args, ws, lds, vcu * NWAVES + wave, G * NWAVES, 0, split ? P0_ITEMS_A : P0_ITEMS_ALL, 1, wave, lane); SEAM(0); }
    if (IN(1)) {
        if (bx >= ncomp) { p0_prologue(args, ws, lds, (bx - ncomp) * NWAVES + wave, nconv * NWAVES, P0_ITEMS_A, P0_ITEMS_ALL, 0, wave, lane); __syncthreads(); }
        pg8::Gemm g{XB, W1T, MP, NSGU, D}; pg8::SplitOrder S; S.init(MP, NSGU, G, bx); S.nblk = ncomp; S.nhalf = 16;
        pg8::EpiSguIn E{UV, ssq_x, lnsum, lnssq};
        pg8::gemm_phase<pg8::EpiSguIn, pg8::SplitOrder, PG8_ALIGN, PG8_SP2>(lds, g, S, E);
        tail_phase(lds, XB, W1T, D, 32, 0, qheads + 0 * 128, E, tid, wave, lane);
        SEAM(1);
    }
    if (IN(2)) { sgu_phase(lds, UV, WSB, lnsum, lnssq, args.in[6], args.in[7], args.in[9], ZQ, args.out + pg8::OUT_SGUV, wave, lane); SEAM(2); }
    if (IN(3)) {
        pg8::Gemm g{ZQ, W2T, MP, D, D}; pg8::StaticOrder S; S.init(MP, D, G, bx);
        pg8::EpiRes<false, true, false> E{nullptr, nullptr, nullptr, XB, ssq_h1};
        pg8::gemm_phase<pg8::EpiRes<false, true, false>, pg8::StaticOrder, PG8_ALIGN, PG8_SP2>(lds, g, S, E);
        tail_phase(lds, ZQ, W2T, D, 16, 0, qheads + 1 * 128, E, tid, wave, lane);
        SEAM(3);
    }
    if (IN(4)) {
        pg8::Gemm g{XB, WGU0, M, NGU, D}; pg8::ExtOrder S; S.init(MP, NGU, G, bx); S.nextra = SAMPLE_MAIN_GU;
        pg8::EpiSwiglu E{ACT, ssq_h1};
        pg8::gemm_phase<pg8::EpiSwiglu, pg8::ExtOrder, PG8_ALIGN, PG8_SP2>(lds, g, S, E);
        tail_phase(lds, XB, WGU0, D, 86 - SAMPLE_MAIN_GU, SAMPLE_MAIN_GU, qheads + 2 * 128, E, tid, wave, lane);
        SEAM(4);
    }
    if (IN(5)) {
        pg8::Gemm g{ACT, WD0, MP, D, DFF}; pg8::PanelOrder S; S.init(MP, D, G, bx);
        pg8::EpiRes<false, true, false> E{nullptr, nullptr, nullptr, XB, ssq_h2};
        pg8::gemm_phase<pg8::EpiRes<false, true, false>, pg8::PanelOrder, PG8_ALIGN, PG8_SP2>(lds, g, S, E);
        tail_phase(lds, ACT, WD0, DFF, 16, 0, qheads + 3 * 128, E, tid, wave, lane);
        SEAM(5);
    }
    if (IN(6)) {
        pg8::Gemm g{XB, WQKV, MP, NQKV, D}; pg8::StaticOrder S; S.init(MP, NQKV, G, bx);
        pg8::EpiQKV E{KB, VB, ZQ, args.out, ssq_h2, args.in[13], args.in[16]};
        pg8::gemm_phase<pg8::EpiQKV, pg8::StaticOrder, PG8_ALIGN, PG8_SP2>(lds, g, S, E);
        tail_phase(lds, XB, WQKV, D, 20, 0, qheads + 4 * 128, E, tid, wave, lane);
        SEAM(6);
    }
    if (IN(7)) { attn_phase(lds, ZQ, KB, VB, args.in[17], OB, tid, wave, lane); SEAM(7); }
    if (IN(8)) {
        pg8::Gemm g{OB, WOT, MP, D, D}; pg8::StaticOrder S; S.init(MP, D, G, bx);
        pg8::EpiRes<false, true, false> E{nullptr, nullptr, nullptr, XB, ssq_h3};
        pg8::gemm_phase<pg8::EpiRes<false, true, false>, pg8::StaticOrder, PG8_ALIGN, PG8_SP2>(lds, g, S, E);
        tail_phase(lds, OB, WOT, D, 16, 0, qheads + 5 * 128, E, tid, wave, lane);
        SEAM(8);
    }
    if (IN(9)) {
        pg8::Gemm g{XB, WGU1, M, NGU, D}; pg8::ExtOrder S; S.init(MP, NGU, G, bx); S.nextra = SAMPLE_MAIN_GU;
        pg8::EpiSwiglu E{ACT, ssq_h3};
        pg8::gemm_phase<pg8::EpiSwiglu, pg8::ExtOrder, PG8_ALIGN, PG8_SP2>(lds, g, S, E);
        tail_phase(lds, XB, WGU1, D, 86 - SAMPLE_MAIN_GU, SAMPLE_MAIN_GU, qheads + 6 * 128, E, tid, wave, lane);
        SEAM(9);
    }
    if (IN(10)) {
        pg8::Gemm g{ACT, WD1, MP, D, DFF}; pg8::PanelOrder S; S.init(MP, D, G, bx);
        pg8::EpiRes<false, false, true> E{nullptr, nullptr, args.out, XB, nullptr};
        pg8::gemm_phase<pg8::EpiRes<false, false, true>, pg8::PanelOrder, PG8_ALIGN, PG8_SP2>(lds, g, S, E);
        tail_phase(lds, ACT, WD1, DFF, 16, 0, qheads + 7 * 128, E, tid, wave, lane);
    }
#undef IN
#undef SEAM
}

extern "C" void kernel_launch(void* const* d_in, const int* in_sizes, int n_in, void* d_out, int out_size, void* d_ws, size_t ws_size, hipStream_t stream) {
    static int grid = 0;
    if (grid == 0) {
        if (n_in != 23 || in_sizes[0] != MP * D || out_size != 36175872 || ws_size < WS_END) {
            fprintf(stderr, "kernel_launch: unexpected shapes (n_in %d, in0 %d, out %d, ws %zu); nothing launched\n", n_in, n_in > 0 ? in_sizes[0] : -1, out_size, ws_size); grid = -1; return; }
        int dev = 0, cus = 0, per_cu = 0;
        if (hipGetDevice(&dev) != hipSuccess || hipDeviceGetAttribute(&cus, hipDeviceAttributeMultiprocessorCount, dev) != hipSuccess) { fprintf(stderr, "kernel_launch: device query failed\n"); grid = -1; return; }
        if (hipFuncSetAttribute((const void*)yoco_fwd, hipFuncAttributeMaxDynamicSharedMemorySize, LDS_BYTES) != hipSuccess) { fprintf(stderr, "kernel_launch: hipFuncSetAttribute failed\n"); grid = -1; return; }
        if (hipOccupancyMaxActiveBlocksPerMultiprocessor(&per_cu, (const void*)yoco_fwd, NWAVES * 64, LDS_BYTES) != hipSuccess || per_cu < 1)
            fprintf(stderr, "kernel_launch: note: occupancy query reports %d workgroups per CU\n", per_cu);
        (void)hipGetLastError();
        grid = cus;
    }
    if (grid < 0) return;
    if (hipMemsetAsync((char*)d_ws + WS_CTL, 0, CTL_ZERO_BYTES, stream) != hipSuccess) { fprintf(stderr, "kernel_launch: memset failed\n"); return; }
    Args a{};
    for (int i = 0; i < 23; ++i) a.in[i] = (const float*)d_in[i];
    a.out = (float*)d_out; a.ws = (unsigned char*)d_ws;
#if MK_ONE_LAUNCH
    a.ph_lo = 0; a.ph_hi = NPHASES;
    hipLaunchKernelGGL(yoco_fwd, dim3(grid), dim3(NWAVES * 64), LDS_BYTES, stream, a);
#else
    for (int p = 0; p < NPHASES; ++p) { a.ph_lo = p; a.ph_hi = p + 1; hipLaunchKernelGGL(yoco_fwd, dim3(grid), dim3(NWAVES * 64), LDS_BYTES, stream, a); }
#endif
    const hipError_t le = hipPeekAtLastError();
    if (le != hipSuccess) fprintf(stderr, "kernel_launch: launch failed: %s\n", hipGetErrorName(le));
}
```

Measured before the change: 5.500 ms.

## Quantize FFN gate/up GEMMs to int8 with per-row and per-column absmax scales

Adds an absmax pass over the FFN gate/up weights and quantizes them to int8 per output column during the weight prologue. It also adds a per-row int8 quantization of the normalized activations, run as its own phase before each gate/up GEMM. Those GEMMs then use the i8 MFMA, with the K loop halved because of the byte packing, and dequantize in a new SwiGLU epilogue. This targets the compute and bandwidth of the largest GEMMs at the cost of int8 accuracy loss, two extra phases with grid-wide barriers, and dropping the PanelOrder schedule for the down projection.

Result: faster. 4.582 ms (-16.7%).

```diff
diff --git a/kernel.hip b/kernel.hip
--- a/kernel.hip
+++ b/kernel.hip
@@ -53,14 +53,6 @@
         u.pm = fm + ((wgid % nig) % gsz); u.pn = (wgid % nig) / gsz; if (nhalf) u.pn = (u.pn & 1) * nhalf + (u.pn >> 1); return true;
     }
 };
-struct PanelOrder : StaticOrder {
-    __device__ bool next(int i, Unit& u) const {
-        if (G != 256 || nM != 32 || nN != 16) return StaticOrder::next(i, u);
-        if (i >= 2) return false;
-        const int x = c & 7, j = c >> 3;
-        u.pm = 4 * x + 2 * i + (j & 1); u.pn = j >> 1; return true;
-    }
-};
 struct ExtOrder : StaticOrder {
     int nextra;
     __device__ bool next(int i, Unit& u) const {
@@ -81,6 +73,7 @@
 __device__ __forceinline__ u32x4 pack8(const f32x4& a, const f32x4& b) { u32x4 w; w.x = cvt_pk_bf16(a[0], a[1]); w.y = cvt_pk_bf16(a[2], a[3]); w.z = cvt_pk_bf16(b[0], b[1]); w.w = cvt_pk_bf16(b[2], b[3]); return w; }
 
 struct EpiSguIn {
+    typedef f32x4 AccT;
     static constexpr bool PERM = true, AFTER_DRAIN = false;
     bf16_t* UV; const u64* ssq; u64* lnsum; u64* lnssq;
     __device__ __forceinline__ void operator()(const f32x4 (&acc)[2][2][4][2], const Unit& u, int wr, int wc, int fr, int fq) const {
@@ -129,6 +122,7 @@
     }
 };
 template <bool RES_F32, bool XBOUT, bool OUT_F32> struct EpiRes {
+    typedef f32x4 AccT;
     static constexpr bool PERM = true, AFTER_DRAIN = false;
     const float* res; const float* res_hi; float* out; bf16_t* XB; u64* ssq_out;
     __device__ __forceinline__ static f32x4 lo4(const u32x4& w) { return (f32x4){__builtin_bit_cast(float, w.x << 16), __builtin_bit_cast(float, w.x & 0xffff0000u), __builtin_bit_cast(float, w.y << 16), __builtin_bit_cast(float, w.y & 0xffff0000u)}; }
@@ -171,6 +165,7 @@
     }
 };
 struct EpiSwiglu {
+    typedef f32x4 AccT;
     static constexpr bool PERM = true, AFTER_DRAIN = false;
     bf16_t* ACT; const u64* ssq;
     __device__ __forceinline__ void operator()(const f32x4 (&acc)[2][2][4][2], const Unit& u, int wr, int wc, int fr, int fq) const {
@@ -203,8 +198,42 @@
         *(u32x2t*)(ACT + (size_t)row * 11008 + pn * HALF + q * 32 + 4 * cg) = w;
     }
 };
+
+struct EpiSwigluI8 {
+    typedef int i32x4 __attribute__((ext_vector_type(4)));
+    typedef i32x4 AccT;
+    static constexpr bool PERM = true, AFTER_DRAIN = false, TAIL_SPLIT = true;
+    bf16_t* ACT; const float* rowscale; const float* colmax;
+    __device__ __forceinline__ void operator()(const i32x4 (&acc)[2][2][4][2], const Unit& u, int wr, int wc, int fr, int fq) const {
+        const int row0 = u.pm * BM + wr * 64 + fr, col0 = u.pn * HALF + wc * 32 + 8 * fq, bcol = u.pn * BM + wc * 32 + 8 * fq;
+        f32x4 cw[2][2];
+#pragma unroll
+        for (int bj = 0; bj < 2; ++bj)
+#pragma unroll
+            for (int n = 0; n < 2; ++n) cw[bj][n] = *(const f32x4*)(colmax + bcol + bj * HALF + 4 * n) * (1.0f / 127.0f);
+        float rs[2][4];
+#pragma unroll
+        for (int ai = 0; ai < 2; ++ai)
+#pragma unroll
+            for (int m = 0; m < 4; ++m) rs[ai][m] = rowscale[row0 + ai * HALF + m * 16];
+#pragma unroll
+        for (int ai = 0; ai < 2; ++ai)
+#pragma unroll
+            for (int m = 0; m < 4; ++m) {
+                const int row = row0 + ai * HALF + m * 16; f32x4 o[2];
+#pragma unroll
+                for (int n = 0; n < 2; ++n) {
+#pragma unroll
+                    for (int j = 0; j < 4; ++j) { const float g = (float)acc[ai][0][m][n][j] * rs[ai][m] * cw[0][n][j], up = (float)acc[ai][1][m][n][j] * rs[ai][m] * cw[1][n][j];
+                        o[n][j] = g * __builtin_amdgcn_rcpf(1.0f + __builtin_amdgcn_exp2f(-1.44269504f * g)) * up; } }
+                *(u32x4*)(ACT + (size_t)row * 11008 + col0) = pack8(o[0], o[1]);
+            }
+    }
+    __device__ __forceinline__ void tail(int, int, int, int, f32x4, f32x4) const {}
+};
 constexpr size_t OUT_KP = 34603008, OUT_VP = 34734080, OUT_KS = 34865152, OUT_VS = 34996224, OUT_SGUV = 35127296;
 struct EpiQKV {
+    typedef f32x4 AccT;
     static constexpr bool PERM = true, AFTER_DRAIN = false;
     bf16_t *KB, *VB, *QB; float* out; const u64* ssq; const float* kg; const float* qg;
     __device__ __forceinline__ void operator()(const f32x4 (&acc)[2][2][4][2], const Unit& u, int wr, int wc, int fr, int fq) const {
@@ -283,6 +312,9 @@
         }
     }
 };
+typedef int i32x4 __attribute__((ext_vector_type(4)));
+__device__ __forceinline__ f32x4 mma16(bf16x8 a, bf16x8 b, f32x4 c) { return __builtin_amdgcn_mfma_f32_16x16x32_bf16(a, b, c, 0, 0, 0); }
+__device__ __forceinline__ i32x4 mma16(bf16x8 a, bf16x8 b, i32x4 c) { return __builtin_amdgcn_mfma_i32_16x16x64_i8(__builtin_bit_cast(i32x4, a), __builtin_bit_cast(i32x4, b), c, 0, 0, 0); }
 template <class Epi, class Sched, bool ALIGN_EPI = false, bool SP2 = false>
 __device__ __forceinline__ void gemm_phase(PG8_LAS unsigned char* lds, const Gemm g, const Sched& S, const Epi& E) {
     const int tid = threadIdx.x, wid = __builtin_amdgcn_readfirstlane(tid >> 6), lane = tid & 63, wr = wid >> 2, wc = wid & 3, fr = lane & 15, fq = lane >> 4;
@@ -303,14 +335,15 @@
 #define PG8_LDA(dst, b, h) do { _Pragma("unroll") for (int m = 0; m < 4; ++m) _Pragma("unroll") for (int k = 0; k < 2; ++k) dst[m][k] = *(const PG8_LAS bf16x8*)(lds + PG8_SA(b, h) + aoff + m * 2048 + k * 1024); } while (0)
 #define PG8_LDB(dst, b, h) do { _Pragma("unroll") for (int n = 0; n < 2; ++n) _Pragma("unroll") for (int k = 0; k < 2; ++k) dst[n][k] = *(const PG8_LAS bf16x8*)(lds + PG8_SB(b, h) + boff + n * 2048 + k * 1024); } while (0)
 #define PG8_MMA(ai, bj, At, Bt) do { __builtin_amdgcn_s_setprio(1); _Pragma("unroll") for (int m = 0; m < 4; ++m) _Pragma("unroll") for (int n = 0; n < 2; ++n) _Pragma("unroll") for (int k = 0; k < 2; ++k) \
-        acc[ai][bj][m][n] = __builtin_amdgcn_mfma_f32_16x16x32_bf16(Bt[n][k], At[m][k], acc[ai][bj][m][n], 0, 0, 0); __builtin_amdgcn_s_setprio(0); } while (0)
+        acc[ai][bj][m][n] = mma16(Bt[n][k], At[m][k], acc[ai][bj][m][n]); __builtin_amdgcn_s_setprio(0); } while (0)
 #define PG8_WAIT_V(n) asm volatile("s_waitcnt vmcnt(" #n ")" ::: "memory")
 #define PG8_WAIT_L(n) asm volatile("s_waitcnt lgkmcnt(" #n ")" ::: "memory")
 #define PG8_BAR __builtin_amdgcn_s_barrier()
 #define PG8_SCHED __builtin_amdgcn_sched_barrier(0)
     Unit cur, nxt; int ui = 0;
     if (!S.next(0, cur)) return;
-    f32x4 acc[2][2][4][2];
+    typedef typename Epi::AccT AccT;
+    AccT acc[2][2][4][2];
 #pragma unroll
     for (int a = 0; a < 2; ++a)
 #pragma unroll
@@ -318,7 +351,7 @@
 #pragma unroll
             for (int m = 0; m < 4; ++m)
 #pragma unroll
-                for (int n = 0; n < 2; ++n) acc[a][b][m][n] = (f32x4){0.f, 0.f, 0.f, 0.f};
+                for (int n = 0; n < 2; ++n) acc[a][b][m][n] = (AccT){0, 0, 0, 0};
     bf16x8 At[4][2], B0[2][2], B1[2][2];
     const char* cA = (const char*)g.A + (size_t)cur.pm * tstep; const char* cB = (const char*)g.Bt + (size_t)cur.pn * tstep;
     S.a_ready(cur);
@@ -382,7 +415,7 @@
 #pragma unroll
                 for (int m = 0; m < 4; ++m)
 #pragma unroll
-                    for (int n = 0; n < 2; ++n) acc[a][b][m][n] = (f32x4){0.f, 0.f, 0.f, 0.f};
+                    for (int n = 0; n < 2; ++n) acc[a][b][m][n] = (AccT){0, 0, 0, 0};
         cur = nxt; cA = nA; cB = nB; ++ui;
         if constexpr (ALIGN_EPI) { if (wr == 1) PG8_BAR; }
     }
@@ -412,7 +445,7 @@
 #ifndef MK_ONE_LAUNCH
 #define MK_ONE_LAUNCH 1
 #endif
-constexpr int NWAVES = 8, NPHASES = 11;
+constexpr int NWAVES = 8, NPHASES = 13;
 constexpr int D = 4096, MP = 8192, MS = 256, M = MP + MS, DFF = 11008, NGU = 2 * DFF, NQKV = 5120, NSGU = 8192;
 constexpr int KV_ROWS = 8192 + 8 * 160;
 constexpr size_t MiB = 1u << 20;
@@ -420,9 +453,12 @@
 constexpr int CW_BAR = 4096, CW_Q = 8192;
 constexpr size_t ST_OFF = 65536, ST_STRIDE = 67584;
 static_assert(ST_STRIDE == (size_t)M * 8 && ST_OFF + 6 * ST_STRIDE <= CTL_ZERO_BYTES, "stat arrays inside the memset region");
+constexpr size_t CM_OFF = 524288, CM_STRIDE = 88064;
+constexpr size_t RS_OFF = 720896;
+static_assert(ST_OFF + 6 * ST_STRIDE <= CM_OFF && CM_OFF + 2 * CM_STRIDE <= RS_OFF && RS_OFF + (size_t)M * 4 <= CTL_ZERO_BYTES, "control region map");
 constexpr size_t WS_WSB = 1 * MiB;
 constexpr size_t WS_W1T = 2 * MiB, WS_W2T = 66 * MiB, WS_WGU0 = 98 * MiB, WS_WD0 = 270 * MiB, WS_WQKV = 356 * MiB, WS_WOT = 396 * MiB, WS_WGU1 = 428 * MiB, WS_WD1 = 600 * MiB;
-constexpr size_t WS_XB = 686 * MiB, WS_H = 752 * MiB, WS_ACT = 884 * MiB, WS_ZQ = 1062 * MiB, WS_O = 1128 * MiB, WS_KB = 1194 * MiB, WS_VB = 1204 * MiB, WS_END = 1214 * MiB;
+constexpr size_t WS_XB = 686 * MiB, WS_H = 752 * MiB  , WS_ACT = 884 * MiB, WS_ZQ = 1062 * MiB, WS_O = 1128 * MiB, WS_KB = 1194 * MiB, WS_VB = 1204 * MiB, WS_END = 1214 * MiB;
 static_assert(WS_W1T + (size_t)NSGU * D * 2 <= WS_W2T && WS_W2T + (size_t)D * D * 2 <= WS_WGU0 && WS_WGU0 + (size_t)NGU * D * 2 <= WS_WD0 && WS_WD0 + (size_t)D * DFF * 2 <= WS_WQKV &&
               WS_WQKV + (size_t)NQKV * D * 2 <= WS_WOT && WS_WOT + (size_t)D * D * 2 <= WS_WGU1 && WS_WGU1 + (size_t)NGU * D * 2 <= WS_WD1 && WS_WD1 + (size_t)D * DFF * 2 <= WS_XB, "weight map");
 static_assert(WS_XB + (size_t)M * D * 2 <= WS_H && WS_H + (size_t)M * D * 4 <= WS_ACT && WS_ACT + (size_t)M * DFF * 2 <= WS_ZQ && WS_ACT + (size_t)M * NSGU * 2 <= WS_ZQ &&
@@ -529,20 +565,23 @@
     const int r3 = (n & ~255) + (((n >> 5) & 1) << 7) + (((n >> 6) & 3) << 5) + (n & 31);
     return map == 0 ? n : (map == 3 ? r3 : r12);
 }
-struct TItem { const float* W; const float* gain; bf16* WT; int K, N, map, coff, k0, n0; };
-struct TRegs { f32x4 v[16]; f32x4 g0, g1; };
+struct TItem { const float* W; const float* gain; bf16* WT; const float* cmax; int K, N, map, coff, k0, n0; };
+struct TRegs { f32x4 v[16]; f32x4 g0, g1; float cm[8]; };
 __device__ __forceinline__ void titem_load(const TItem& t, TRegs& R, const float* dummy, int lane) {
     const float* p = t.W + (size_t)(t.k0 + (lane >> 4)) * t.N + t.n0 + 4 * (lane & 15);
 #pragma unroll
     for (int i = 0; i < 16; ++i) R.v[i] = __builtin_nontemporal_load((const f32x4*)(p + (size_t)(4 * i) * t.N));
     const float* gp = (t.gain ? t.gain + t.k0 : dummy + (t.k0 & 4095)) + 8 * (lane & 7);
     R.g0 = *(const f32x4*)gp; R.g1 = *(const f32x4*)(gp + 4);
+    const float* cp = t.cmax ? t.cmax : dummy;
+#pragma unroll
+    for (int j = 0; j < 8; ++j) R.cm[j] = cp[t.cmax ? maprow(t.map, t.n0 + 8 * j + (lane >> 3) + t.coff) : j];
 }
 __device__ __forceinline__ void titem_lds_write(const TRegs& R, LAS float* scr, int lane) {
 #pragma unroll
     for (int i = 0; i < 16; ++i) { const int kk = 4 * i + (lane >> 4), c4 = (lane & 15) ^ (((kk >> 3) & 3) << 1); *(LAS f32x4*)(scr + kk * 64 + 4 * c4) = R.v[i]; }
 }
-__device__ __forceinline__ void titem_emit(const TItem& t, f32x4 g0, f32x4 g1, LAS float* scr, int lane) {
+__device__ __forceinline__ void titem_emit(const TItem& t, f32x4 g0, f32x4 g1, const float (&cm)[8], LAS float* scr, int lane) {
     LDS_WAIT(); asm volatile("" ::: "memory");
     const int c = lane & 7, nn = lane >> 3;
     const bool hg = t.gain != nullptr; const f32x4 one = {1.f, 1.f, 1.f, 1.f};
@@ -550,8 +589,17 @@
     const int sw = (c & 3) << 1;
 #pragma unroll
     for (int j = 0; j < 8; ++j) { const int n = 8 * j + nn; const LAS float* sp = scr + (8 * c) * 64 + ((((n >> 2) ^ sw) << 2) | (n & 3));
+        const size_t drow = (size_t)maprow(t.map, t.n0 + n + t.coff);
+        if (t.cmax) {
+            const float inv = cm[j] > 0.f ? 127.0f / cm[j] : 0.f;
+            const int q0 = __float2int_rn(sp[0 * 64] * g0.x * inv), q1 = __float2int_rn(sp[1 * 64] * g0.y * inv), q2 = __float2int_rn(sp[2 * 64] * g0.z * inv), q3 = __float2int_rn(sp[3 * 64] * g0.w * inv);
+            const int q4 = __float2int_rn(sp[4 * 64] * g1.x * inv), q5 = __float2int_rn(sp[5 * 64] * g1.y * inv), q6 = __float2int_rn(sp[6 * 64] * g1.z * inv), q7 = __float2int_rn(sp[7 * 64] * g1.w * inv);
+            v2u o; o.x = (unsigned)(q0 & 255) | ((unsigned)(q1 & 255) << 8) | ((unsigned)(q2 & 255) << 16) | ((unsigned)q3 << 24);
+            o.y = (unsigned)(q4 & 255) | ((unsigned)(q5 & 255) << 8) | ((unsigned)(q6 & 255) << 16) | ((unsigned)q7 << 24);
+            __builtin_nontemporal_store(o, (GAS v2u*)((unsigned char*)t.WT + drow * t.K + t.k0 + 8 * c));
+        } else {
         v4u o; o.x = pk2(sp[0 * 64] * g0.x, sp[1 * 64] * g0.y); o.y = pk2(sp[2 * 64] * g0.z, sp[3 * 64] * g0.w); o.z = pk2(sp[4 * 64] * g1.x, sp[5 * 64] * g1.y); o.w = pk2(sp[6 * 64] * g1.z, sp[7 * 64] * g1.w);
-        __builtin_nontemporal_store(o, (GAS v4u*)(t.WT + (size_t)maprow(t.map, t.n0 + n + t.coff) * t.K + t.k0 + 8 * c)); }
+        __builtin_nontemporal_store(o, (GAS v4u*)(t.WT + drow * t.K + t.k0 + 8 * c)); } }
     LDS_WAIT(); asm volatile("" ::: "memory");
 }
 struct Args { const float* in[23]; float* out; unsigned char* ws; int ph_lo, ph_hi; };
@@ -562,17 +610,17 @@
     constexpr int IT_1 = 64 * 128, IT_SQ = 64 * 64, IT_G = 64 * 172, IT_D = 172 * 64, IT_KV = 64 * 16;
     constexpr int NITEMS = IT_1 + IT_SQ + 2 * IT_G + IT_D + IT_KV + IT_SQ + IT_SQ + 2 * IT_G + IT_D;
     auto describe = [&](int it) -> TItem {
-        TItem t; int r = it; t.gain = nullptr; t.K = 4096; t.N = 4096; t.map = 0; t.coff = 0;
+        TItem t; int r = it; t.gain = nullptr; t.cmax = nullptr; t.K = 4096; t.N = 4096; t.map = 0; t.coff = 0;
         if (r < IT_1) { t.W = a.in[5]; t.gain = a.in[4]; t.WT = (bf16*)(ws + WS_W1T); t.N = 8192; }
         else if ((r -= IT_1) < IT_SQ) { t.W = a.in[10]; t.WT = (bf16*)(ws + WS_W2T); }
-        else if ((r -= IT_SQ) < IT_G) { t.W = a.in[20]; t.gain = a.in[19]; t.WT = (bf16*)(ws + WS_WGU0); t.N = DFF; t.map = 1; }
-        else if ((r -= IT_G) < IT_G) { t.W = a.in[21]; t.gain = a.in[19]; t.WT = (bf16*)(ws + WS_WGU0); t.N = DFF; t.map = 2; }
+        else if ((r -= IT_SQ) < IT_G) { t.W = a.in[20]; t.gain = a.in[19]; t.WT = (bf16*)(ws + WS_WGU0); t.N = DFF; t.map = 1; t.cmax = (const float*)(ws + CM_OFF); }
+        else if ((r -= IT_G) < IT_G) { t.W = a.in[21]; t.gain = a.in[19]; t.WT = (bf16*)(ws + WS_WGU0); t.N = DFF; t.map = 2; t.cmax = (const float*)(ws + CM_OFF); }
         else if ((r -= IT_G) < IT_D) { t.W = a.in[22]; t.WT = (bf16*)(ws + WS_WD0); t.K = DFF; }
         else if ((r -= IT_D) < IT_KV) { t.W = a.in[12]; t.gain = a.in[11]; t.WT = (bf16*)(ws + WS_WQKV); t.N = 1024; t.map = 3; }
         else if ((r -= IT_KV) < IT_SQ) { t.W = a.in[15]; t.gain = a.in[14]; t.WT = (bf16*)(ws + WS_WQKV); t.map = 3; t.coff = 1024; }
         else if ((r -= IT_SQ) < IT_SQ) { t.W = a.in[18]; t.WT = (bf16*)(ws + WS_WOT); }
-        else if ((r -= IT_SQ) < IT_G) { t.W = a.in[20] + (size_t)D * DFF; t.gain = a.in[19] + D; t.WT = (bf16*)(ws + WS_WGU1); t.N = DFF; t.map = 1; }
-        else if ((r -= IT_G) < IT_G) { t.W = a.in[21] + (size_t)D * DFF; t.gain = a.in[19] + D; t.WT = (bf16*)(ws + WS_WGU1); t.N = DFF; t.map = 2; }
+        else if ((r -= IT_SQ) < IT_G) { t.W = a.in[20] + (size_t)D * DFF; t.gain = a.in[19] + D; t.WT = (bf16*)(ws + WS_WGU1); t.N = DFF; t.map = 1; t.cmax = (const float*)(ws + CM_OFF + CM_STRIDE); }
+        else if ((r -= IT_G) < IT_G) { t.W = a.in[21] + (size_t)D * DFF; t.gain = a.in[19] + D; t.WT = (bf16*)(ws + WS_WGU1); t.N = DFF; t.map = 2; t.cmax = (const float*)(ws + CM_OFF + CM_STRIDE); }
         else { r -= IT_G; t.W = a.in[22] + (size_t)D * DFF; t.WT = (bf16*)(ws + WS_WD1); t.K = DFF; }
         const int nblk = t.N >> 6, kb = r / nblk; t.k0 = 64 * kb; t.n0 = 64 * (r - kb * nblk);
         return t;
@@ -586,8 +634,8 @@
         for (int j = 0; j < count; j += 2) {
             const int i2 = first + (j + 2) * NGW, i3 = first + (j + 3) * NGW;
             const TItem tc = describe(i2 <= last ? i2 : last), td = describe(i3 <= last ? i3 : last);
-            { titem_lds_write(ra, scr, lane); const f32x4 g0 = ra.g0, g1 = ra.g1; titem_load(tc, ra, dummy, lane); titem_emit(ta, g0, g1, scr, lane); }
-            { titem_lds_write(rb, scr, lane); const f32x4 g0 = rb.g0, g1 = rb.g1; titem_load(td, rb, dummy, lane); titem_emit(tb, g0, g1, scr, lane); }
+            { titem_lds_write(ra, scr, lane); const f32x4 g0 = ra.g0, g1 = ra.g1; float cm[8]; _Pragma("unroll") for (int q = 0; q < 8; ++q) cm[q] = ra.cm[q]; titem_load(tc, ra, dummy, lane); titem_emit(ta, g0, g1, cm, scr, lane); }
+            { titem_lds_write(rb, scr, lane); const f32x4 g0 = rb.g0, g1 = rb.g1; float cm[8]; _Pragma("unroll") for (int q = 0; q < 8; ++q) cm[q] = rb.cm[q]; titem_load(td, rb, dummy, lane); titem_emit(tb, g0, g1, cm, scr, lane); }
             ta = tc; tb = td;
         }
         asm volatile("s_waitcnt vmcnt(0)" ::: "memory");
@@ -617,6 +665,56 @@
     }
 }
 
+
+__device__ __forceinline__ void absmax_pass(const Args& a, unsigned char* ws, int gw, int NGW, int lane) {
+    constexpr int PER = 16 * 172, NIT = 4 * PER;
+    const int r = lane >> 4;
+    for (int it = gw; it < NIT; it += NGW) {
+        const int mat = it / PER, rem = it - mat * PER, kg = rem / 172, nb = rem - kg * 172, l = mat >> 1, up = mat & 1;
+        const float* W = (up ? a.in[21] : a.in[20]) + (size_t)l * D * DFF; const float* gain = a.in[19] + l * D;
+        unsigned* cmax = (unsigned*)(ws + CM_OFF + (size_t)l * CM_STRIDE);
+        const int k0 = 256 * kg, n0 = 64 * nb;
+        const float* p = W + (size_t)(k0 + r) * DFF + n0 + 4 * (lane & 15);
+        f32x4 va[16], vb[16]; float ga[16], gb[16];
+#define AM_LOAD(v_, g_, sb_) do { _Pragma("unroll") for (int i = 0; i < 16; ++i) { v_[i] = __builtin_nontemporal_load((const f32x4*)(p + (size_t)(64 * (sb_) + 4 * i) * DFF)); g_[i] = gain[k0 + 64 * (sb_) + 4 * i + r]; } } while (0)
+#define AM_MAX(v_, g_) do { _Pragma("unroll") for (int i = 0; i < 16; ++i) { m0 = fmaxf(m0, fabsf(v_[i].x * g_[i])); m1 = fmaxf(m1, fabsf(v_[i].y * g_[i])); m2 = fmaxf(m2, fabsf(v_[i].z * g_[i])); m3 = fmaxf(m3, fabsf(v_[i].w * g_[i])); } } while (0)
+        float m0 = 0.f, m1 = 0.f, m2 = 0.f, m3 = 0.f;
+        AM_LOAD(va, ga, 0); AM_LOAD(vb, gb, 1);
+        AM_MAX(va, ga); AM_LOAD(va, ga, 2);
+        AM_MAX(vb, gb); AM_LOAD(vb, gb, 3);
+        AM_MAX(va, ga); AM_MAX(vb, gb);
+#undef AM_LOAD
+#undef AM_MAX
+        m0 = fmaxf(m0, __shfl_xor(m0, 16)); m0 = fmaxf(m0, __shfl_xor(m0, 32)); m1 = fmaxf(m1, __shfl_xor(m1, 16)); m1 = fmaxf(m1, __shfl_xor(m1, 32));
+        m2 = fmaxf(m2, __shfl_xor(m2, 16)); m2 = fmaxf(m2, __shfl_xor(m2, 32)); m3 = fmaxf(m3, __shfl_xor(m3, 16)); m3 = fmaxf(m3, __shfl_xor(m3, 32));
+        if (lane < 16) {
+            unsigned* cp = cmax + maprow(1 + up, n0 + 4 * lane);
+            (void)__hip_atomic_fetch_max(cp + 0, __builtin_bit_cast(unsigned, m0), __ATOMIC_RELAXED, __HIP_MEMORY_SCOPE_AGENT);
+            (void)__hip_atomic_fetch_max(cp + 1, __builtin_bit_cast(unsigned, m1), __ATOMIC_RELAXED, __HIP_MEMORY_SCOPE_AGENT);
+            (void)__hip_atomic_fetch_max(cp + 2, __builtin_bit_cast(unsigned, m2), __ATOMIC_RELAXED, __HIP_MEMORY_SCOPE_AGENT);
+            (void)__hip_atomic_fetch_max(cp + 3, __builtin_bit_cast(unsigned, m3), __ATOMIC_RELAXED, __HIP_MEMORY_SCOPE_AGENT);
+        }
+    }
+}
+__device__ __forceinline__ void quant_rows(const bf16* XB, const u64* ssq, unsigned char* A8, float* rowscale, int gw, int NGW, int lane) {
+    for (int m = gw; m < M; m += NGW) {
+        const v4u* xr = (const v4u*)(XB + (size_t)m * D) + lane; v4u w[8]; unsigned mx = 0u;
+#pragma unroll
+        for (int j = 0; j < 8; ++j) { w[j] = xr[64 * j];
+#pragma unroll
+            for (int q = 0; q < 4; ++q) { const unsigned t = w[j][q] & 0x7fff7fffu; const unsigned lo = t & 0xffffu, hi = t >> 16; mx = mx > lo ? mx : lo; mx = mx > hi ? mx : hi; } }
+#pragma unroll
+        for (int o = 1; o < 64; o <<= 1) { const unsigned t = (unsigned)__shfl_xor((int)mx, o); mx = mx > t ? mx : t; }
+        const float fmx = __builtin_bit_cast(float, mx << 16), inv = fmx > 0.f ? 127.0f / fmx : 0.f;
+        v2u* orow = (v2u*)(A8 + (size_t)m * D) + lane;
+#pragma unroll
+        for (int j = 0; j < 8; ++j) { unsigned b[8];
+#pragma unroll
+            for (int q = 0; q < 4; ++q) { b[2 * q] = (unsigned)__float2int_rn(bflo(w[j][q]) * inv) & 255u; b[2 * q + 1] = (unsigned)__float2int_rn(bfhi(w[j][q]) * inv) & 255u; }
+            v2u o; o.x = b[0] | (b[1] << 8) | (b[2] << 16) | (b[3] << 24); o.y = b[4] | (b[5] << 8) | (b[6] << 16) | (b[7] << 24); orow[64 * j] = o; }
+        if (lane == 0) rowscale[m] = fmx * (1.0f / 127.0f) * rsqrtf((float)ssq[m] * (pg8::FIX_INV * (1.0f / 4096.0f)) + 1e-6f);
+    }
+}
 __device__ __forceinline__ void sgu_phase(LAS unsigned char* lds, const bf16* UV, const bf16* WSB, const u64* lnsum, const u64* lnssq, const float* ln_g, const float* ln_b,
                                           const float* b_s, bf16* Z, float* out_sguv, int wave, int lane) {
     const int fr = lane & 15, fq = lane >> 4;
@@ -830,13 +928,15 @@
     bf16* const WQKV = (bf16*)(ws + WS_WQKV); bf16* const WOT = (bf16*)(ws + WS_WOT); bf16* const WGU1 = (bf16*)(ws + WS_WGU1); bf16* const WD1 = (bf16*)(ws + WS_WD1);
     bf16* const XB = (bf16*)(ws + WS_XB); bf16* const ACT = (bf16*)(ws + WS_ACT); bf16* const UV = (bf16*)(ws + WS_ACT);
     bf16* const ZQ = (bf16*)(ws + WS_ZQ); bf16* const OB = (bf16*)(ws + WS_O); bf16* const KB = (bf16*)(ws + WS_KB); bf16* const VB = (bf16*)(ws + WS_VB); bf16* const WSB = (bf16*)(ws + WS_WSB);
+    unsigned char* const A8 = ws + WS_H; float* const rowscale = (float*)(ws + RS_OFF); const float* const cmax0 = (const float*)(ws + CM_OFF); const float* const cmax1 = (const float*)(ws + CM_OFF + CM_STRIDE);
     unsigned* const qheads = (unsigned*)ws + CW_Q;
     u64* const ssq_x = (u64*)(ws + ST_OFF); u64* const lnsum = (u64*)(ws + ST_OFF + ST_STRIDE); u64* const lnssq = (u64*)(ws + ST_OFF + 2 * ST_STRIDE);
     u64* const ssq_h1 = (u64*)(ws + ST_OFF + 3 * ST_STRIDE); u64* const ssq_h2 = (u64*)(ws + ST_OFF + 4 * ST_STRIDE); u64* const ssq_h3 = (u64*)(ws + ST_OFF + 5 * ST_STRIDE);
 
     const bool split = (G == 256) && (NCONV > 0);
     const int nconv = split ? NCONV : 0, ncomp = G - nconv;
-    if (IN(0)) { p0_prologue(args, ws, lds, vcu * NWAVES + wave, G * NWAVES, 0, split ? P0_ITEMS_A : P0_ITEMS_ALL, 1, wave, lane); SEAM(0); }
+    if (IN(0)) { absmax_pass(args, ws, vcu * NWAVES + wave, G * NWAVES, lane); if (!split && MK_ONE_LAUNCH) xcd_barrier(bar);
+                 p0_prologue(args, ws, lds, vcu * NWAVES + wave, G * NWAVES, 0, split ? P0_ITEMS_A : P0_ITEMS_ALL, 1, wave, lane); SEAM(0); }
     if (IN(1)) {
         if (bx >= ncomp) { p0_prologue(args, ws, lds, (bx - ncomp) * NWAVES + wave, nconv * NWAVES, P0_ITEMS_A, P0_ITEMS_ALL, 0, wave, lane); __syncthreads(); }
         pg8::Gemm g{XB, W1T, MP, NSGU, D}; pg8::SplitOrder S; S.init(MP, NSGU, G, bx); S.nblk = ncomp; S.nhalf = 16;
@@ -853,46 +953,46 @@
         tail_phase(lds, ZQ, W2T, D, 16, 0, qheads + 1 * 128, E, tid, wave, lane);
         SEAM(3);
     }
-    if (IN(4)) {
-        pg8::Gemm g{XB, WGU0, M, NGU, D}; pg8::ExtOrder S; S.init(MP, NGU, G, bx); S.nextra = SAMPLE_MAIN_GU;
-        pg8::EpiSwiglu E{ACT, ssq_h1};
-        pg8::gemm_phase<pg8::EpiSwiglu, pg8::ExtOrder, PG8_ALIGN, PG8_SP2>(lds, g, S, E);
-        tail_phase(lds, XB, WGU0, D, 86 - SAMPLE_MAIN_GU, SAMPLE_MAIN_GU, qheads + 2 * 128, E, tid, wave, lane);
-        SEAM(4);
-    }
+    if (IN(4)) { quant_rows(XB, ssq_h1, A8, rowscale, vcu * NWAVES + wave, G * NWAVES, lane); SEAM(4); }
     if (IN(5)) {
-        pg8::Gemm g{ACT, WD0, MP, D, DFF}; pg8::PanelOrder S; S.init(MP, D, G, bx);
+        pg8::Gemm g{(const bf16*)A8, WGU0, M, NGU, D / 2}; pg8::ExtOrder S; S.init(MP, NGU, G, bx); S.nextra = 86;
+        pg8::EpiSwigluI8 E{ACT, rowscale, cmax0};
+        pg8::gemm_phase<pg8::EpiSwigluI8, pg8::ExtOrder, PG8_ALIGN, PG8_SP2>(lds, g, S, E);
+        SEAM(5);
+    }
+    if (IN(6)) {
+        pg8::Gemm g{ACT, WD0, MP, D, DFF}; pg8::StaticOrder S; S.init(MP, D, G, bx);
         pg8::EpiRes<false, true, false> E{nullptr, nullptr, nullptr, XB, ssq_h2};
-        pg8::gemm_phase<pg8::EpiRes<false, true, false>, pg8::PanelOrder, PG8_ALIGN, PG8_SP2>(lds, g, S, E);
+        pg8::gemm_phase<pg8::EpiRes<false, true, false>, pg8::StaticOrder, PG8_ALIGN, PG8_SP2>(lds, g, S, E);
         tail_phase(lds, ACT, WD0, DFF, 16, 0, qheads + 3 * 128, E, tid, wave, lane);
-        SEAM(5);
-    }
-    if (IN(6)) {
+        SEAM(6);
+    }
+    if (IN(7)) {
         pg8::Gemm g{XB, WQKV, MP, NQKV, D}; pg8::StaticOrder S; S.init(MP, NQKV, G, bx);
         pg8::EpiQKV E{KB, VB, ZQ, args.out, ssq_h2, args.in[13], args.in[16]};
         pg8::gemm_phase<pg8::EpiQKV, pg8::StaticOrder, PG8_ALIGN, PG8_SP2>(lds, g, S, E);
         tail_phase(lds, XB, WQKV, D, 20, 0, qheads + 4 * 128, E, tid, wave, lane);
-        SEAM(6);
-    }
-    if (IN(7)) { attn_phase(lds, ZQ, KB, VB, args.in[17], OB, tid, wave, lane); SEAM(7); }
-    if (IN(8)) {
+        SEAM(7);
+    }
+    if (IN(8)) { attn_phase(lds, ZQ, KB, VB, args.in[17], OB, tid, wave, lane); SEAM(8); }
+    if (IN(9)) {
         pg8::Gemm g{OB, WOT, MP, D, D}; pg8::StaticOrder S; S.init(MP, D, G, bx);
         pg8::EpiRes<false, true, false> E{nullptr, nullptr, nullptr, XB, ssq_h3};
         pg8::gemm_phase<pg8::EpiRes<false, true, false>, pg8::StaticOrder, PG8_ALIGN, PG8_SP2>(lds, g, S, E);
         tail_phase(lds, OB, WOT, D, 16, 0, qheads + 5 * 128, E, tid, wave, lane);
-        SEAM(8);
-    }
-    if (IN(9)) {
-        pg8::Gemm g{XB, WGU1, M, NGU, D}; pg8::ExtOrder S; S.init(MP, NGU, G, bx); S.nextra = SAMPLE_MAIN_GU;
-        pg8::EpiSwiglu E{ACT, ssq_h3};
-        pg8::gemm_phase<pg8::EpiSwiglu, pg8::ExtOrder, PG8_ALIGN, PG8_SP2>(lds, g, S, E);
-        tail_phase(lds, XB, WGU1, D, 86 - SAMPLE_MAIN_GU, SAMPLE_MAIN_GU, qheads + 6 * 128, E, tid, wave, lane);
         SEAM(9);
     }
-    if (IN(10)) {
-        pg8::Gemm g{ACT, WD1, MP, D, DFF}; pg8::PanelOrder S; S.init(MP, D, G, bx);
+    if (IN(10)) { quant_rows(XB, ssq_h3, A8, rowscale, vcu * NWAVES + wave, G * NWAVES, lane); SEAM(10); }
+    if (IN(11)) {
+        pg8::Gemm g{(const bf16*)A8, WGU1, M, NGU, D / 2}; pg8::ExtOrder S; S.init(MP, NGU, G, bx); S.nextra = 86;
+        pg8::EpiSwigluI8 E{ACT, rowscale, cmax1};
+        pg8::gemm_phase<pg8::EpiSwigluI8, pg8::ExtOrder, PG8_ALIGN, PG8_SP2>(lds, g, S, E);
+        SEAM(11);
+    }
+    if (IN(12)) {
+        pg8::Gemm g{ACT, WD1, MP, D, DFF}; pg8::StaticOrder S; S.init(MP, D, G, bx);
         pg8::EpiRes<false, false, true> E{nullptr, nullptr, args.out, XB, nullptr};
-        pg8::gemm_phase<pg8::EpiRes<false, false, true>, pg8::PanelOrder, PG8_ALIGN, PG8_SP2>(lds, g, S, E);
+        pg8::gemm_phase<pg8::EpiRes<false, false, true>, pg8::StaticOrder, PG8_ALIGN, PG8_SP2>(lds, g, S, E);
         tail_phase(lds, ACT, WD1, DFF, 16, 0, qheads + 7 * 128, E, tid, wave, lane);
     }
 #undef IN
```
